# Kernel tuning notes

Hardware: AMD Instinct MI355X
Metric: run time of the kernel (lower is better)

Reference implementation:

```python
"""Hybrid streaming-encoder trunk: 4 interleaved layers with sandwich RMSNorm.

Even layers use a short gated convolution mixer (LFM2 style). Odd layers use a chunked
gMLP spatial-gating mixer. Every layer also has a 4-head cross-attention into 256 memory
tokens. Each layer's single combined input projection is partitioned into
[mixer paths | memory-attention queries | SiLU gate]. The mixer output and the memory
read are concatenated, multiplied by SiLU(gate), passed through one output projection,
post-normed, and added to the residual.

Inputs:  x (BATCH, SEQ, D_MODEL), mem (BATCH, 256, D_MODEL), plus the parameters.
Output:  (BATCH, SEQ, D_MODEL)
"""
import jax, jax.numpy as jnp
from jax import lax

D_MODEL = 4096
BATCH = 1
SEQ = 16384
DEPTH = 4

N_MIXERS = 2
N_MEM = 256
MIX_WIDTH = D_MODEL
MEM_HEADS = 4
MEM_WIDTH = MIX_WIDTH // 4
MEM_HEAD_DIM = MEM_WIDTH // MEM_HEADS
BRANCH_WIDTH = MIX_WIDTH - MEM_WIDTH
CONV_WIDTH = 3
GMLP_BLOCK = 128
GMLP_GROUPS = 8
GMLP_GROUP_DIM = BRANCH_WIDTH // GMLP_GROUPS
CONV_IN_WIDTH = 3 * BRANCH_WIDTH + MEM_WIDTH + MIX_WIDTH
GMLP_IN_WIDTH = 2 * BRANCH_WIDTH + MEM_WIDTH + MIX_WIDTH
N_CONV_LAYERS = (DEPTH + 1) // 2
N_GMLP_LAYERS = DEPTH // 2
RMS_EPS = 1e-6
LN_EPS = 1e-5


def rms_norm(x, g):
    xf = x.astype(jnp.float32)
    y = xf * lax.rsqrt(jnp.mean(xf * xf, axis=-1, keepdims=True) + RMS_EPS)
    return (y * g.astype(jnp.float32)).astype(x.dtype)


def layer_norm(x, g, b):
    xf = x.astype(jnp.float32)
    mu = jnp.mean(xf, axis=-1, keepdims=True)
    xc = xf - mu
    y = xc * lax.rsqrt(jnp.mean(xc * xc, axis=-1, keepdims=True) + LN_EPS)
    return (y * g.astype(jnp.float32) + b.astype(jnp.float32)).astype(x.dtype)


def memory_attention(q, mem, mem_g, w_kv):
    b, s, _ = q.shape
    m = mem.shape[1]
    kv = rms_norm(mem, mem_g) @ w_kv
    k, v = jnp.split(kv, 2, axis=-1)
    q = q.reshape(b, s, MEM_HEADS, MEM_HEAD_DIM)
    k = k.reshape(b, m, MEM_HEADS, MEM_HEAD_DIM)
    v = v.reshape(b, m, MEM_HEADS, MEM_HEAD_DIM)
    scores = jnp.einsum('bshd,bmhd->bhsm', q, k).astype(jnp.float32) * (MEM_HEAD_DIM ** -0.5)
    p = jax.nn.softmax(scores, axis=-1).astype(v.dtype)
    o = jnp.einsum('bhsm,bmhd->bshd', p, v)
    return o.reshape(b, s, MEM_WIDTH)


def causal_short_conv(h, w):
    s = h.shape[1]
    hp = jnp.pad(h, ((0, 0), (CONV_WIDTH - 1, 0), (0, 0)))
    out = hp[:, 0:s] * w[0]
    for k in range(1, CONV_WIDTH):
        out = out + hp[:, k:k + s] * w[k]
    return out


def conv_branch(paths, w_conv):
    b_gate, c_gate, h = jnp.split(paths, 3, axis=-1)
    return b_gate * causal_short_conv(c_gate * h, w_conv)


def gmlp_branch(paths, ln_g, ln_b, w_s, b_s):
    z = jax.nn.gelu(paths)
    u, v = jnp.split(z, 2, axis=-1)
    v = layer_norm(v, ln_g, ln_b)
    b, s, _ = v.shape
    n_blocks = s // GMLP_BLOCK
    v = v.reshape(b, n_blocks, GMLP_BLOCK, GMLP_GROUPS, GMLP_GROUP_DIM)
    mask = jnp.tril(jnp.ones((GMLP_BLOCK, GMLP_BLOCK), dtype=bool))
    w = jnp.where(mask[None], w_s, jnp.zeros_like(w_s))
    f = jnp.einsum('gts,bnsgd->bntgd', w, v) + jnp.transpose(b_s)[None, None, :, :, None]
    return u * f.reshape(b, s, BRANCH_WIDTH)


def setup_inputs(seed: int = 0) -> dict:
    key = jax.random.key(seed)
    ks = jax.random.split(key, 16)
    f32 = jnp.float32
    x = jax.random.normal(ks[0], (BATCH, SEQ, D_MODEL), f32)
    mem = jax.random.normal(ks[1], (BATCH, N_MEM, D_MODEL), f32)
    pre_norm_g = 1.0 + 0.1 * jax.random.normal(ks[2], (DEPTH, D_MODEL), f32)
    post_norm_g = 1.0 + 0.1 * jax.random.normal(ks[3], (DEPTH, D_MODEL), f32)
    mem_norm_g = 1.0 + 0.1 * jax.random.normal(ks[4], (DEPTH, D_MODEL), f32)
    w_mem_kv = jax.random.normal(ks[5], (DEPTH, D_MODEL, 2 * MEM_WIDTH), f32) * D_MODEL ** -0.5
    w_out = jax.random.normal(ks[6], (DEPTH, MIX_WIDTH, D_MODEL), f32) * MIX_WIDTH ** -0.5
    conv_w_in = jax.random.normal(ks[7], (N_CONV_LAYERS, D_MODEL, CONV_IN_WIDTH), f32) * D_MODEL ** -0.5
    conv_w = jax.random.normal(ks[8], (N_CONV_LAYERS, CONV_WIDTH, BRANCH_WIDTH), f32) * CONV_WIDTH ** -0.5
    gmlp_w_in = jax.random.normal(ks[9], (N_GMLP_LAYERS, D_MODEL, GMLP_IN_WIDTH), f32) * D_MODEL ** -0.5
    gmlp_ln_g = 1.0 + 0.1 * jax.random.normal(ks[10], (N_GMLP_LAYERS, BRANCH_WIDTH), f32)
    gmlp_ln_b = 0.02 * jax.random.normal(ks[11], (N_GMLP_LAYERS, BRANCH_WIDTH), f32)
    gmlp_w_s = jax.random.normal(ks[12], (N_GMLP_LAYERS, GMLP_GROUPS, GMLP_BLOCK, GMLP_BLOCK), f32) * GMLP_BLOCK ** -0.5
    gmlp_b_s = 1.0 + 0.1 * jax.random.normal(ks[13], (N_GMLP_LAYERS, GMLP_GROUPS, GMLP_BLOCK), f32)
    return {"x": x, "mem": mem, "pre_norm_g": pre_norm_g, "post_norm_g": post_norm_g,
            "mem_norm_g": mem_norm_g, "w_mem_kv": w_mem_kv, "w_out": w_out,
            "conv_w_in": conv_w_in, "conv_w": conv_w, "gmlp_w_in": gmlp_w_in,
            "gmlp_ln_g": gmlp_ln_g, "gmlp_ln_b": gmlp_ln_b, "gmlp_w_s": gmlp_w_s,
            "gmlp_b_s": gmlp_b_s}


def reference(x, mem, pre_norm_g, post_norm_g, mem_norm_g, w_mem_kv, w_out,
              conv_w_in, conv_w, gmlp_w_in, gmlp_ln_g, gmlp_ln_b, gmlp_w_s, gmlp_b_s):
    for i in range(DEPTH):
        h = rms_norm(x, pre_norm_g[i])
        j = i // N_MIXERS
        if i % N_MIXERS == 0:
            proj = h @ conv_w_in[j]
            paths, q, z = jnp.split(proj, [3 * BRANCH_WIDTH, 3 * BRANCH_WIDTH + MEM_WIDTH], axis=-1)
            branch = conv_branch(paths, conv_w[j])
        else:
            proj = h @ gmlp_w_in[j]
            paths, q, z = jnp.split(proj, [2 * BRANCH_WIDTH, 2 * BRANCH_WIDTH + MEM_WIDTH], axis=-1)
            branch = gmlp_branch(paths, gmlp_ln_g[j], gmlp_ln_b[j], gmlp_w_s[j], gmlp_b_s[j])
        mem_out = memory_attention(q, mem, mem_norm_g[i], w_mem_kv[i])
        y = jnp.concatenate([branch, mem_out], axis=-1) * jax.nn.silu(z)
        y = y @ w_out[i]
        x = x + rms_norm(y, post_norm_g[i])
    return x
```

## Files before the change

kernel.hip:

```cpp
#include <hip/hip_runtime.h>
#include <cstdio>
#include <cstdint>
namespace pg8 {
#define PG8_LAS __attribute__((address_space(3)))
typedef unsigned short bf16_t;
typedef short bf16x8 __attribute__((ext_vector_type(8)));
typedef float f32x4 __attribute__((ext_vector_type(4)));
typedef unsigned u32x4 __attribute__((ext_vector_type(4)));
constexpr int BM = 256, BK = 64, HALF = 128, HTB = HALF * BK * 2  , STAGE_BYTES = 8 * HTB, NXCD = 8, WGM = 8;

__host__ __device__ __forceinline__ int lds_byte(int r, int c) { const int st = (r >> 4) * 2 + (c >> 5), rr = r & 15, cc = c & 31, ob = rr * 64 + cc * 2; return st * 1024 + (ob ^ (((ob >> 9) & 1) << 5)); }
__host__ __device__ __forceinline__ void stage_rc(int b, int& R, int& C) { const int st = b / 1024, sb = b % 1024, swz = sb ^ (((sb >> 9) & 1) << 5); R = (st >> 1) * 16 + swz / 64; C = (st & 1) * 32 + (swz % 64) / 2; }
__host__ __device__ __forceinline__ int perm32(int rho) { const int n = rho >> 4, i = rho & 15; return 8 * (i >> 2) + 4 * n + (i & 3); }

struct Unit { int pm, pn; };
struct Gemm { const bf16_t* A; const bf16_t* Bt; int M, N, K; };

struct StaticOrder {
    int nM, nN, nwg, G, c;
    __host__ __device__ void init(int M, int N, int G_, int c_) { nM = M / BM; nN = N / BM; nwg = nM * nN; G = G_; c = c_; }
    __host__ __device__ bool next(int i, Unit& u) const {
        const long L = (long)i * G + c; if (L >= nwg) return false;
        int wgid = (int)L; { const int q = nwg / NXCD, r = nwg % NXCD, xcd = wgid % NXCD, off = wgid / NXCD; wgid = (xcd < r ? xcd * (q + 1) : r * (q + 1) + (xcd - r) * q) + off; }
        const int nig = WGM * nN, gid = wgid / nig, fm = gid * WGM, gsz = (nM - fm) < WGM ? (nM - fm) : WGM;
        u.pm = fm + ((wgid % nig) % gsz); u.pn = (wgid % nig) / gsz; return true;
    }
    __device__ __forceinline__ void a_ready(const Unit&) const {}
    __device__ __forceinline__ void done(const Unit&) const {}
    __device__ __forceinline__ int apm(const Unit& u) const { return u.pm; }
    __device__ __forceinline__ int bpn(const Unit& u) const { return u.pn; }
};
struct FakeOrder : StaticOrder {
    __device__ __forceinline__ int apm(const Unit&) const { return 0; }
    __device__ __forceinline__ int bpn(const Unit&) const { return 0; }
};


__device__ __forceinline__ unsigned cvt_pk_bf16(float lo, float hi) { unsigned r; asm("v_cvt_pk_bf16_f32 %0, %1, %2" : "=v"(r) : "v"(lo), "v"(hi)); return r; }
__device__ __forceinline__ float silu_f(float z) { return z * __builtin_amdgcn_rcpf(1.0f + __builtin_amdgcn_exp2f(-1.44269504f * z)); }
__device__ __forceinline__ float gelu_f(float x) { const float u = x * (0.7978845608f + 0.0356774081f * x * x); return x * __builtin_amdgcn_rcpf(1.0f + __builtin_amdgcn_exp2f(-2.88539008f * u)); }
__device__ __forceinline__ unsigned short f2bf1(float f) { unsigned u = __builtin_bit_cast(unsigned, f); return (unsigned short)((u + 0x7fffu + ((u >> 16) & 1u)) >> 16); }

struct EpiProj {
    static constexpr bool PERM = false, AFTER_DRAIN = false;
    bf16_t* base; float* vst; int gm;
    static constexpr size_t OFF_A2 = (size_t)48 << 20, OFF_Q = (size_t)96 << 20, OFF_SZ = (size_t)112 << 20;
    __device__ __forceinline__ void operator()(const f32x4 (&acc)[2][2][4][2], const Unit& u, int wr, int wc, int fr, int fq) const {
        asm volatile("" : "+v"(fr), "+v"(fq));
        const int pn = u.pn; int kind, p;
        if (gm == 0) { if (pn < 24) { kind = 0; p = pn; } else if (pn < 48) { kind = 1; p = pn - 24; } else if (pn < 52) { kind = 3; p = pn - 48; } else { kind = 4; p = pn - 52; } }
        else         { if (pn < 24) { kind = 2; p = pn; } else if (pn < 36) { kind = 5; p = pn - 24; } else if (pn < 40) { kind = 3; p = pn - 36; } else { kind = 4; p = pn - 40; } }
        const int row0 = u.pm * BM + wr * 64 + fr;
        if (kind <= 2) {
            bf16_t* O = base + ((kind == 1) ? OFF_A2 : (size_t)0); const int col0 = 128 * p + 32 * wc + 8 * fq;
#pragma unroll
            for (int ai = 0; ai < 2; ++ai)
#pragma unroll
                for (int m = 0; m < 4; ++m) { const int r = row0 + ai * HALF + m * 16;
                    f32x4 o[2];
#pragma unroll
                    for (int n = 0; n < 2; ++n) { const f32x4 a = acc[ai][0][m][n], b = acc[ai][1][m][n];
#pragma unroll
                        for (int j = 0; j < 4; ++j) o[n][j] = (kind == 0) ? a[j] * silu_f(b[j]) : (kind == 1) ? a[j] * b[j] : gelu_f(a[j]) * silu_f(b[j]); }
                    u32x4 w; w.x = cvt_pk_bf16(o[0][0], o[0][1]); w.y = cvt_pk_bf16(o[0][2], o[0][3]); w.z = cvt_pk_bf16(o[1][0], o[1][1]); w.w = cvt_pk_bf16(o[1][2], o[1][3]);
                    *(u32x4*)(O + (size_t)r * 3072 + col0) = w; }
        } else {
            bf16_t* O = base + ((kind == 3) ? OFF_Q : (kind == 4) ? OFF_SZ : OFF_A2); const int ldo = (kind == 5) ? 3072 : 1024; const int col0 = 256 * p + 32 * wc + 8 * fq;
#pragma unroll
            for (int ai = 0; ai < 2; ++ai)
#pragma unroll
                for (int m = 0; m < 4; ++m) { const int r = row0 + ai * HALF + m * 16; float s1 = 0.f, s2 = 0.f;
#pragma unroll
                    for (int bj = 0; bj < 2; ++bj) { f32x4 o[2];
#pragma unroll
                        for (int n = 0; n < 2; ++n) { const f32x4 a = acc[ai][bj][m][n];
#pragma unroll
                            for (int j = 0; j < 4; ++j) { const float v = (kind == 3) ? a[j] * 0.0625f : (kind == 4) ? silu_f(a[j]) : gelu_f(a[j]); o[n][j] = v; s1 += v; s2 += v * v; } }
                        u32x4 w; w.x = cvt_pk_bf16(o[0][0], o[0][1]); w.y = cvt_pk_bf16(o[0][2], o[0][3]); w.z = cvt_pk_bf16(o[1][0], o[1][1]); w.w = cvt_pk_bf16(o[1][2], o[1][3]);
                        *(u32x4*)(O + (size_t)r * ldo + col0 + bj * HALF) = w; }
                    if (kind == 5) { s1 += __shfl_xor(s1, 16); s1 += __shfl_xor(s1, 32); s2 += __shfl_xor(s2, 16); s2 += __shfl_xor(s2, 32);
                        if (fq == 0) { float* q = vst + ((size_t)r * 48 + p * 4 + wc) * 2; q[0] = s1; q[1] = s2; } } }
        }
    }
};
struct EpiOut {
    static constexpr bool PERM = false, AFTER_DRAIN = false;
    bf16_t* YO; float* yss;
    __device__ __forceinline__ void operator()(const f32x4 (&acc)[2][2][4][2], const Unit& u, int wr, int wc, int fr, int fq) const {
        asm volatile("" : "+v"(fr), "+v"(fq));
        const int row0 = u.pm * BM + wr * 64 + fr, col0 = 256 * u.pn + 32 * wc + 8 * fq;
#pragma unroll
        for (int ai = 0; ai < 2; ++ai)
#pragma unroll
            for (int m = 0; m < 4; ++m) { const int r = row0 + ai * HALF + m * 16; float ss = 0.f;
#pragma unroll
                for (int bj = 0; bj < 2; ++bj) { const f32x4 a = acc[ai][bj][m][0], b = acc[ai][bj][m][1];
                    ss += (a[0] * a[0] + a[1] * a[1]) + (a[2] * a[2] + a[3] * a[3]) + (b[0] * b[0] + b[1] * b[1]) + (b[2] * b[2] + b[3] * b[3]);
                    u32x4 w; w.x = cvt_pk_bf16(a[0], a[1]); w.y = cvt_pk_bf16(a[2], a[3]); w.z = cvt_pk_bf16(b[0], b[1]); w.w = cvt_pk_bf16(b[2], b[3]);
                    *(u32x4*)(YO + (size_t)r * 4096 + col0 + bj * HALF) = w; }
                ss += __shfl_xor(ss, 16); ss += __shfl_xor(ss, 32);
                if (fq == 0) yss[(size_t)r * 64 + u.pn * 4 + wc] = ss; }
    }
};
struct EpiKV {
    static constexpr bool PERM = false, AFTER_DRAIN = false;
    bf16_t* KV;
    __device__ __forceinline__ void operator()(const f32x4 (&acc)[2][2][4][2], const Unit& u, int wr, int wc, int fr, int fq) const {
        asm volatile("" : "+v"(fr), "+v"(fq));
        const int l = u.pn >> 3, t = u.pn & 7; bf16_t* base = KV + (size_t)l * (2 * 256 * 1024); const int row0 = wr * 64 + fr;
#pragma unroll
        for (int ai = 0; ai < 2; ++ai)
#pragma unroll
            for (int m = 0; m < 4; ++m) { const int r = row0 + ai * HALF + m * 16;
#pragma unroll
                for (int bj = 0; bj < 2; ++bj) { const f32x4 a = acc[ai][bj][m][0], b = acc[ai][bj][m][1];
                    if (t < 4) { u32x4 w; w.x = cvt_pk_bf16(a[0], a[1]); w.y = cvt_pk_bf16(a[2], a[3]); w.z = cvt_pk_bf16(b[0], b[1]); w.w = cvt_pk_bf16(b[2], b[3]);
                        *(u32x4*)(base + (size_t)r * 1024 + 256 * t + bj * HALF + 32 * wc + 8 * fq) = w; }
                    else { bf16_t* vt = base + 256 * 1024 + (size_t)(256 * (t - 4) + bj * HALF + 32 * wc + 8 * fq) * 256 + r;
#pragma unroll
                        for (int j = 0; j < 4; ++j) { vt[(size_t)j * 256] = f2bf1(a[j]); vt[(size_t)(4 + j) * 256] = f2bf1(b[j]); } } } }
    }
};
template <class Epi, class Sched, bool ALIGN_EPI = false, bool SP2 = false>
__device__ __forceinline__ void gemm_phase(PG8_LAS unsigned char* lds, const Gemm g, const Sched& S, const Epi& E) {
    int tid_ = threadIdx.x; asm volatile("" : "+v"(tid_));
    const int tid = tid_, wid = __builtin_amdgcn_readfirstlane(tid >> 6), lane = tid & 63, wr = wid >> 2, wc = wid & 3, fr = lane & 15, fq = lane >> 4;
    const int K = g.K, nt = K / BK;
    unsigned voffA[2], voffB[2];
#pragma unroll
    for (int i = 0; i < 2; ++i) { int R, C; stage_rc(tid * 16 + i * 8192, R, C); const int Rb = Epi::PERM ? ((R & ~31) + perm32(R & 31)) : R;
        voffA[i] = (unsigned)(R * K + C) * 2u; voffB[i] = (unsigned)(Rb * K + C) * 2u; }
    const size_t kstep = (size_t)(BK * 2);
    const size_t hstep = (size_t)HALF * K * 2;
    const size_t tstep = 2 * hstep;
    const unsigned ldsw = (unsigned)wid * 1024u;
    const int aoff = lds_byte(wr * 64 + fr, fq * 8), boff = lds_byte(wc * 32 + fr, fq * 8);
#define PG8_SA(b, h) (((b) * 2 + (h)) * HTB)
#define PG8_SB(b, h) ((4 + (b) * 2 + (h)) * HTB)
#define PG8_STAGE(bufoff, gbase, voff) do { _Pragma("unroll") for (int _i = 0; _i < 2; ++_i) \
        __builtin_amdgcn_global_load_lds((const unsigned*)((const char*)(gbase) + (voff)[_i]), (PG8_LAS unsigned*)(lds + (bufoff) + ldsw + _i * 8192), 16, 0, 0); } while (0)
#define PG8_LDA(dst, b, h) do { _Pragma("unroll") for (int m = 0; m < 4; ++m) _Pragma("unroll") for (int k = 0; k < 2; ++k) dst[m][k] = *(const PG8_LAS bf16x8*)(lds + PG8_SA(b, h) + aoff + m * 2048 + k * 1024); } while (0)
#define PG8_LDB(dst, b, h) do { _Pragma("unroll") for (int n = 0; n < 2; ++n) _Pragma("unroll") for (int k = 0; k < 2; ++k) dst[n][k] = *(const PG8_LAS bf16x8*)(lds + PG8_SB(b, h) + boff + n * 2048 + k * 1024); } while (0)
#define PG8_MMA(ai, bj, At, Bt) do { __builtin_amdgcn_s_setprio(1); _Pragma("unroll") for (int m = 0; m < 4; ++m) _Pragma("unroll") for (int n = 0; n < 2; ++n) _Pragma("unroll") for (int k = 0; k < 2; ++k) \
        acc[ai][bj][m][n] = __builtin_amdgcn_mfma_f32_16x16x32_bf16(Bt[n][k], At[m][k], acc[ai][bj][m][n], 0, 0, 0); __builtin_amdgcn_s_setprio(0); } while (0)
#define PG8_WAIT_V(n) asm volatile("s_waitcnt vmcnt(" #n ")" ::: "memory")
#define PG8_WAIT_L(n) asm volatile("s_waitcnt lgkmcnt(" #n ")" ::: "memory")
#define PG8_BAR __builtin_amdgcn_s_barrier()
#define PG8_SCHED __builtin_amdgcn_sched_barrier(0)
    Unit cur, nxt; int ui = 0;
    if (!S.next(0, cur)) return;
    f32x4 acc[2][2][4][2];
#pragma unroll
    for (int a = 0; a < 2; ++a)
#pragma unroll
        for (int b = 0; b < 2; ++b)
#pragma unroll
            for (int m = 0; m < 4; ++m)
#pragma unroll
                for (int n = 0; n < 2; ++n) acc[a][b][m][n] = (f32x4){0.f, 0.f, 0.f, 0.f};
    bf16x8 At[4][2], B0[2][2], B1[2][2];
    const char* cA = (const char*)g.A + (size_t)S.apm(cur) * tstep; const char* cB = (const char*)g.Bt + (size_t)S.bpn(cur) * tstep;
    S.a_ready(cur);
    if constexpr (SP2) {
        PG8_STAGE(PG8_SB(0, 0), cB, voffB); PG8_STAGE(PG8_SB(0, 1), cB + hstep, voffB); PG8_STAGE(PG8_SA(0, 0), cA, voffA); PG8_STAGE(PG8_SA(0, 1), cA + hstep, voffA);
        if (wr == 1) PG8_BAR;
        PG8_WAIT_V(2); PG8_BAR;
        PG8_STAGE(PG8_SB(1, 0), cB + kstep, voffB); PG8_STAGE(PG8_SA(1, 0), cA + kstep, voffA); PG8_STAGE(PG8_SB(1, 1), cB + hstep + kstep, voffB);
        PG8_WAIT_V(6); PG8_BAR;
    } else {
        PG8_STAGE(PG8_SB(0, 0), cB, voffB); PG8_STAGE(PG8_SA(0, 0), cA, voffA); PG8_STAGE(PG8_SB(0, 1), cB + hstep, voffB); PG8_STAGE(PG8_SA(0, 1), cA + hstep, voffA);
        if (wr == 1) PG8_BAR;
        PG8_WAIT_V(4); PG8_BAR;
        PG8_STAGE(PG8_SB(1, 0), cB + kstep, voffB); PG8_STAGE(PG8_SA(1, 0), cA + kstep, voffA); PG8_STAGE(PG8_SB(1, 1), cB + hstep + kstep, voffB);
        PG8_WAIT_V(6); PG8_BAR;
    }
    for (;;) {
        const bool has_next = S.next(ui + 1, nxt);
        const char* nA = has_next ? (const char*)g.A + (size_t)S.apm(nxt) * tstep : cA; const char* nB = has_next ? (const char*)g.Bt + (size_t)S.bpn(nxt) * tstep : cB;
        for (int t = 0; t < nt; t += 2) {
            const bool last = (t == nt - 2);
            const char* a1 = cA + (size_t)(t + 1) * kstep;
            const char* a2 = last ? nA : cA + (size_t)(t + 2) * kstep; const char* b2 = last ? nB : cB + (size_t)(t + 2) * kstep;
            const char* a3 = a2 + kstep; const char* b3 = b2 + kstep;
            if (last && has_next) S.a_ready(nxt);
            if constexpr (SP2) {
            PG8_LDB(B0, 0, 0); PG8_LDB(B1, 0, 1); PG8_SCHED; PG8_LDA(At, 0, 0); PG8_STAGE(PG8_SA(1, 1), a1 + hstep, voffA);
            PG8_WAIT_V(8); PG8_WAIT_L(0); PG8_BAR; PG8_MMA(0, 0, At, B0); PG8_MMA(0, 1, At, B1); PG8_BAR; PG8_SCHED;
            PG8_LDA(At, 0, 1); PG8_STAGE(PG8_SB(0, 0), b2, voffB); PG8_STAGE(PG8_SB(0, 1), b2 + hstep, voffB); PG8_STAGE(PG8_SA(0, 0), a2, voffA);
            PG8_WAIT_V(8); PG8_WAIT_L(0); PG8_BAR; PG8_MMA(1, 0, At, B0); PG8_MMA(1, 1, At, B1); PG8_BAR; PG8_SCHED;
            PG8_LDB(B0, 1, 0); PG8_LDB(B1, 1, 1); PG8_SCHED; PG8_LDA(At, 1, 0); PG8_STAGE(PG8_SA(0, 1), a2 + hstep, voffA);
            PG8_WAIT_V(8); PG8_WAIT_L(0); PG8_BAR; PG8_MMA(0, 0, At, B0); PG8_MMA(0, 1, At, B1); PG8_BAR; PG8_SCHED;
            PG8_LDA(At, 1, 1); PG8_STAGE(PG8_SB(1, 0), b3, voffB); PG8_STAGE(PG8_SB(1, 1), b3 + hstep, voffB); PG8_STAGE(PG8_SA(1, 0), a3, voffA);
            PG8_WAIT_V(8); PG8_WAIT_L(0); PG8_BAR; PG8_MMA(1, 0, At, B0); PG8_MMA(1, 1, At, B1); PG8_BAR; PG8_SCHED;
            } else {
            PG8_LDB(B0, 0, 0); PG8_SCHED; PG8_LDA(At, 0, 0); PG8_STAGE(PG8_SA(1, 1), a1 + hstep, voffA);
            PG8_WAIT_L(8); PG8_BAR; PG8_WAIT_L(0); PG8_MMA(0, 0, At, B0); PG8_BAR; PG8_SCHED;
            PG8_LDB(B1, 0, 1); PG8_STAGE(PG8_SB(0, 0), b2, voffB);
            PG8_BAR; PG8_WAIT_L(0); PG8_MMA(0, 1, At, B1); PG8_BAR;
            PG8_LDA(At, 0, 1); PG8_STAGE(PG8_SA(0, 0), a2, voffA);
            PG8_BAR; PG8_WAIT_L(0); PG8_MMA(1, 0, At, B0); PG8_BAR; PG8_SCHED;
            PG8_STAGE(PG8_SB(0, 1), b2 + hstep, voffB);
            PG8_WAIT_V(6); PG8_BAR; PG8_MMA(1, 1, At, B1); PG8_BAR;
            PG8_LDB(B0, 1, 0); PG8_SCHED; PG8_LDA(At, 1, 0); PG8_STAGE(PG8_SA(0, 1), a2 + hstep, voffA);
            PG8_WAIT_L(8); PG8_BAR; PG8_WAIT_L(0); PG8_MMA(0, 0, At, B0); PG8_BAR; PG8_SCHED;
            PG8_LDB(B1, 1, 1); PG8_STAGE(PG8_SB(1, 0), b3, voffB);
            PG8_BAR; PG8_WAIT_L(0); PG8_MMA(0, 1, At, B1); PG8_BAR;
            PG8_LDA(At, 1, 1); PG8_STAGE(PG8_SA(1, 0), a3, voffA);
            PG8_BAR; PG8_WAIT_L(0); PG8_MMA(1, 0, At, B0); PG8_BAR; PG8_SCHED;
            PG8_STAGE(PG8_SB(1, 1), b3 + hstep, voffB);
            PG8_WAIT_V(6); PG8_BAR; PG8_MMA(1, 1, At, B1); PG8_BAR;
            }
        }
        if constexpr (ALIGN_EPI) { if (wr == 0) PG8_BAR; }
        if constexpr (!Epi::AFTER_DRAIN) { E(acc, cur, wr, wc, fr, fq); S.done(cur); }
        if (!has_next) break;
#pragma unroll
        for (int a = 0; a < 2; ++a)
#pragma unroll
            for (int b = 0; b < 2; ++b)
#pragma unroll
                for (int m = 0; m < 4; ++m)
#pragma unroll
                    for (int n = 0; n < 2; ++n) acc[a][b][m][n] = (f32x4){0.f, 0.f, 0.f, 0.f};
        cur = nxt; cA = nA; cB = nB; ++ui;
        if constexpr (ALIGN_EPI) { if (wr == 1) PG8_BAR; }
    }
    PG8_WAIT_V(0);
    if constexpr (!ALIGN_EPI) { if (wr == 0) PG8_BAR; }
    PG8_BAR;
    if constexpr (Epi::AFTER_DRAIN) { E.fused(acc, cur, wr, wc, fr, fq, lds, wid, lane); S.done(cur); }
#undef PG8_SA
#undef PG8_SB
#undef PG8_STAGE
#undef PG8_LDA
#undef PG8_LDB
#undef PG8_MMA
#undef PG8_WAIT_V
#undef PG8_WAIT_L
#undef PG8_BAR
#undef PG8_SCHED
}
}

constexpr int SEQ = 16384, DM = 4096, DEPTH = 4, NMEM = 256, BRW = 3072, MEMW = 1024, NHEAD = 4, HDIM = 256;
constexpr int NIN_CONV = 14336, NIN_GMLP = 11264, NKV = 2048;
constexpr float RMS_EPS = 1e-6f, LNORM_EPS = 1e-5f;
constexpr int NWAVES = 8;
#ifndef MK_ONE_LAUNCH
#define MK_ONE_LAUNCH 1
#endif
constexpr int NPHASE = 2 + 4 * DEPTH;
#ifndef REP_P0
#define REP_P0 1
#endif
#ifndef REP_P1
#define REP_P1 1
#endif
#ifndef REP_P2
#define REP_P2 1
#endif
#ifndef REP_P3
#define REP_P3 1
#endif
#ifndef REP_KV
#define REP_KV 1
#endif
#ifndef REP_BAR
#define REP_BAR 1
#endif
#ifndef GP_ALIGN
#define GP_ALIGN true
#endif
#ifndef GP_SP2
#define GP_SP2 true
#endif
#ifndef FAKE_P3
#define FAKE_P3 0
#endif
#ifndef REP_SYNC
#define REP_SYNC 0
#endif
#ifndef GRID_PER_LAYER
#define GRID_PER_LAYER 1
#endif

constexpr size_t MiB = 1u << 20;
constexpr size_t WS_CTL = 0, CTL_ZERO_BYTES = 1 * MiB;
constexpr size_t WS_WIN = 2 * MiB;
constexpr size_t WIN_OFF0 = 0, WIN_OFF1 = 112 * MiB, WIN_OFF2 = 200 * MiB, WIN_OFF3 = 312 * MiB;
constexpr size_t WS_WOUT = WS_WIN + 400 * MiB;
constexpr size_t WS_WKV = WS_WOUT + 128 * MiB;
constexpr size_t WS_MEMB = WS_WKV + 64 * MiB;
constexpr size_t WS_KV = WS_MEMB + 2 * MiB;
constexpr size_t WS_XB = WS_KV + 4 * MiB;
constexpr size_t WS_A1 = WS_XB + 128 * MiB;
constexpr size_t WS_A2 = WS_A1 + 96 * MiB;
constexpr size_t WS_Q = WS_A2 + 96 * MiB;
constexpr size_t WS_SZ = WS_Q + 32 * MiB;
constexpr size_t WS_Y = WS_SZ + 32 * MiB;
constexpr size_t WS_YO = WS_Y + 128 * MiB;
constexpr size_t WS_RSTD = WS_YO + 128 * MiB;
constexpr size_t WS_RSTDM = WS_RSTD + 1 * MiB;
constexpr size_t WS_VST = WS_RSTDM + 1 * MiB;
constexpr size_t WS_YSS = WS_VST + 6 * MiB;
constexpr size_t WS_HN = WS_YSS + 4 * MiB;
constexpr size_t WS_END = WS_HN + 128 * MiB;
static_assert(WS_A2 - WS_A1 == 2 * pg8::EpiProj::OFF_A2 && WS_Q - WS_A1 == 2 * pg8::EpiProj::OFF_Q && WS_SZ - WS_A1 == 2 * pg8::EpiProj::OFF_SZ, "EpiProj output offsets");
constexpr int CW_BAR = 4096;

constexpr int RING_BYTES = 131072;
constexpr int LDS_BYTES = 147456;
constexpr int MISC_OFF = LDS_BYTES - 128;

#define GAS __attribute__((address_space(1)))
#define LAS __attribute__((address_space(3)))
typedef unsigned short bf16;
typedef unsigned v4u __attribute__((ext_vector_type(4)));
typedef unsigned v2u __attribute__((ext_vector_type(2)));
typedef float f32x4 __attribute__((ext_vector_type(4)));
typedef short bf16x8 __attribute__((ext_vector_type(8)));
#define LDS_WAIT() asm volatile("s_waitcnt lgkmcnt(0)" ::: "memory")
__device__ __forceinline__ unsigned f2bf(float f) { unsigned u = __builtin_bit_cast(unsigned, f); return (u + 0x7fffu + ((u >> 16) & 1u)) >> 16; }
__device__ __forceinline__ unsigned pk2(float lo, float hi) { return pg8::cvt_pk_bf16(lo, hi); }
__device__ __forceinline__ float bflo(unsigned w) { return __builtin_bit_cast(float, w << 16); }
__device__ __forceinline__ float bfhi(unsigned w) { return __builtin_bit_cast(float, w & 0xffff0000u); }
__device__ __forceinline__ float wave_sum(float v) {
#pragma unroll
    for (int o = 1; o < 64; o <<= 1) v += __shfl_xor(v, o);
    return v;
}

#define XB_TMO      128
#define XB_XCNT(j)  (256  + 64 * (j))
#define XB_XSUB(j)  (1280 + 64 * (j))
#define XB_XGEN(j)  (2304 + 64 * (j))
#define XB_TOP      3328
#define XB_TOPGEN   3392
#define XCD_BAR_WORDS 3456
#define XB_SPIN_CAP (1u << 18)

__device__ __forceinline__ unsigned xb_ld(unsigned* p)              { return __hip_atomic_load(p, __ATOMIC_RELAXED, __HIP_MEMORY_SCOPE_AGENT); }
__device__ __forceinline__ unsigned xb_add(unsigned* p, unsigned v) { return __hip_atomic_fetch_add(p, v, __ATOMIC_RELAXED, __HIP_MEMORY_SCOPE_AGENT); }
__device__ __forceinline__ unsigned xb_xcc_id() { return (unsigned)__builtin_amdgcn_s_getreg((3 << 11) | 20) & 0xFu; }
#define XB_SPIN(cond, bar) do { unsigned _sp = 0; while (cond) { __builtin_amdgcn_s_sleep(1); \
    if ((++_sp & 255u) == 0u) { if (xb_ld(&(bar)[XB_TMO])) break; if (_sp > XB_SPIN_CAP) { atomicAdd(&(bar)[XB_TMO], 1u); break; } } } } while (0)

struct XcdBarrier {
    unsigned* bar; unsigned x;
    volatile LAS unsigned* st;
};
__device__ __forceinline__ XcdBarrier xcd_barrier_post(unsigned* bar, volatile LAS unsigned* st) {
    XcdBarrier b; b.bar = bar; b.x = xb_xcc_id(); b.st = st;
    if (threadIdx.x == 0) (void)xb_add(&bar[XB_XCNT(b.x)], 1u);
    return b;
}
__device__ __forceinline__ void xcd_barrier_complete(unsigned* bar, unsigned x, unsigned& nloc, unsigned& nx) {
    const unsigned G = gridDim.x * gridDim.y * gridDim.z;
    unsigned sum, cnt, mine, sp = 0u;
    for (;;) {
        sum = 0u; cnt = 0u; mine = 0u;
#pragma unroll
        for (unsigned j = 0; j < 16; ++j) { const unsigned c = xb_ld(&bar[XB_XCNT(j)]); sum += c; cnt += (c > 0u) ? 1u : 0u; mine = (j == x) ? c : mine; }
        if (sum == G) break;
        __builtin_amdgcn_s_sleep(1);
        if ((++sp & 255u) == 0u) { if (xb_ld(&bar[XB_TMO])) break; if (sp > XB_SPIN_CAP) { atomicAdd(&bar[XB_TMO], 1u); break; } }
    }
    nloc = mine > 0u ? mine : 1u; nx = cnt > 0u ? cnt : 1u;
}
__device__ __forceinline__ void xcd_barrier(const XcdBarrier& b) {
    asm volatile("s_waitcnt vmcnt(0)" ::: "memory");
    __syncthreads();
    if (threadIdx.x == 0) {
        unsigned* bar = b.bar;
        __builtin_amdgcn_s_waitcnt(0);
        unsigned nloc = b.st[0], nx = b.st[1];
        if (nloc == 0u) { xcd_barrier_complete(bar, b.x, nloc, nx); b.st[0] = nloc; b.st[1] = nx; }
        const unsigned old = xb_add(&bar[XB_XSUB(b.x)], 1u);
        const unsigned gen = old / nloc;
        if (old + 1u == (gen + 1u) * nloc) {
            __builtin_amdgcn_fence(__ATOMIC_RELEASE, "agent");
            asm volatile("s_waitcnt vmcnt(0)" ::: "memory");
            const unsigned og = xb_add(&bar[XB_TOP], 1u);
            const unsigned tg = og / nx;
            if (og + 1u == (tg + 1u) * nx) xb_add(&bar[XB_TOPGEN], 1u);
            else XB_SPIN(xb_ld(&bar[XB_TOPGEN]) == tg, bar);
            __builtin_amdgcn_fence(__ATOMIC_ACQUIRE, "agent");
            xb_add(&bar[XB_XGEN(b.x)], 1u);
            asm volatile("s_waitcnt vmcnt(0)" ::: "memory");
        } else {
            XB_SPIN(xb_ld(&bar[XB_XGEN(b.x)]) == gen, bar);
            __builtin_amdgcn_fence(__ATOMIC_ACQUIRE, "agent");
            asm volatile("s_waitcnt vmcnt(0)" ::: "memory");
        }
    }
    __syncthreads();
}

__device__ __forceinline__ int src32_conv(int gi) { const int pn = gi >> 3, bj = (gi >> 2) & 1, wc = gi & 3;
    if (pn < 24) return (bj ? 10240 : 0) + 128 * pn + 32 * wc;
    if (pn < 48) return (bj ? 6144 : 3072) + 128 * (pn - 24) + 32 * wc;
    if (pn < 52) return 9216 + 256 * (pn - 48) + 128 * bj + 32 * wc;
    return 13312 + 256 * (pn - 52) + 128 * bj + 32 * wc; }
__device__ __forceinline__ int src32_gmlp(int gi) { const int pn = gi >> 3, bj = (gi >> 2) & 1, wc = gi & 3;
    if (pn < 24) return (bj ? 7168 : 0) + 128 * pn + 32 * wc;
    if (pn < 36) return 3072 + 256 * (pn - 24) + 128 * bj + 32 * wc;
    if (pn < 40) return 6144 + 256 * (pn - 36) + 128 * bj + 32 * wc;
    return 10240 + 256 * (pn - 40) + 128 * bj + 32 * wc; }
__device__ __forceinline__ void cvt_item(const float* W, int N, int src32, const float* gk, bf16* WT, int slot0, int k0, LAS float* scr, int lane) {
#pragma unroll 8
    for (int i = 0; i < 32; ++i) { const int kk = 2 * i + (lane >> 5); scr[kk * 33 + (lane & 31)] = W[(size_t)(k0 + kk) * N + src32 + (lane & 31)]; }
    const int c = lane & 7;
    f32x4 g0 = (f32x4){1.f, 1.f, 1.f, 1.f}, g1 = g0;
    if (gk) { g0 = *(const f32x4*)(gk + k0 + 8 * c); g1 = *(const f32x4*)(gk + k0 + 8 * c + 4); }
    LDS_WAIT(); asm volatile("" ::: "memory");
#pragma unroll
    for (int j = 0; j < 4; ++j) { const int n = (lane >> 3) + 8 * j; const LAS float* s = scr + (8 * c) * 33 + pg8::perm32(n);
        v4u o; o.x = pk2(s[0 * 33] * g0[0], s[1 * 33] * g0[1]); o.y = pk2(s[2 * 33] * g0[2], s[3 * 33] * g0[3]); o.z = pk2(s[4 * 33] * g1[0], s[5 * 33] * g1[1]); o.w = pk2(s[6 * 33] * g1[2], s[7 * 33] * g1[3]);
        *(v4u*)(WT + (size_t)(slot0 + n) * DM + k0 + 8 * c) = o; }
    LDS_WAIT(); asm volatile("" ::: "memory");
}
__device__ __forceinline__ void row_to_bf16(const float* xr, float* rms_out  , bf16* nrow, int lane) {
    f32x4 v[16]; float ss = 0.f;
#pragma unroll
    for (int i = 0; i < 8; ++i) { const int col = 512 * i + 8 * lane; const f32x4 a = *(const f32x4*)(xr + col), b = *(const f32x4*)(xr + col + 4); v[2 * i] = a; v[2 * i + 1] = b;
        ss += (a[0] * a[0] + a[1] * a[1]) + (a[2] * a[2] + a[3] * a[3]) + (b[0] * b[0] + b[1] * b[1]) + (b[2] * b[2] + b[3] * b[3]); }
    ss = wave_sum(ss);
    const float rms = sqrtf(ss * (1.0f / DM) + RMS_EPS), rs = 1.0f / rms;
    if (rms_out && lane == 0) *rms_out = rms;
#pragma unroll
    for (int i = 0; i < 8; ++i) { const int col = 512 * i + 8 * lane; const f32x4 a = v[2 * i], b = v[2 * i + 1];
        v4u n; n.x = pk2(a[0] * rs, a[1] * rs); n.y = pk2(a[2] * rs, a[3] * rs); n.z = pk2(b[0] * rs, b[1] * rs); n.w = pk2(b[2] * rs, b[3] * rs); *(v4u*)(nrow + col) = n; }
}

struct Args { const float* in[14]; float* out; unsigned char* ws; int ph_lo, ph_hi; };

__device__ __forceinline__ void p0_convert(const Args& a, unsigned char* ws, LAS unsigned char* lds, int gw, int NGW, int wave, int lane) {
    LAS float* scr = (LAS float*)(lds + wave * 16384);
    const float* x = a.in[0]; const float* mem = a.in[1]; const float* pre_g = a.in[2]; const float* mem_g = a.in[4];
    const float* w_kv = a.in[5]; const float* w_out = a.in[6]; const float* conv_w_in = a.in[7]; const float* gmlp_w_in = a.in[9];
    constexpr int I_KV = 64 * (NKV / 32), I_OUT = 64 * (DM / 32), I_CONV = 64 * (NIN_CONV / 32), I_GMLP = 64 * (NIN_GMLP / 32);
    constexpr int NITEMS = 4 * I_KV + 4 * I_OUT + 2 * I_CONV + 2 * I_GMLP;
    for (int it = gw; it < NITEMS; it += NGW) {
        int r = it; const float* W; const float* gk; bf16* WT; int N, ng, type;
        if (r < 4 * I_KV) { const int l = r / I_KV; r -= l * I_KV; W = w_kv + (size_t)l * DM * NKV; N = NKV; ng = NKV / 32; type = 2; gk = mem_g + l * DM; WT = (bf16*)(ws + WS_WKV) + (size_t)l * NKV * DM; }
        else { r -= 4 * I_KV;
            if (r < 4 * I_OUT) { const int l = r / I_OUT; r -= l * I_OUT; W = w_out + (size_t)l * DM * DM; N = DM; ng = DM / 32; type = 2; gk = nullptr; WT = (bf16*)(ws + WS_WOUT) + (size_t)l * DM * DM; }
            else { r -= 4 * I_OUT;
                if (r < 2 * I_CONV) { const int j = r / I_CONV; r -= j * I_CONV; W = conv_w_in + (size_t)j * DM * NIN_CONV; N = NIN_CONV; ng = NIN_CONV / 32; type = 0; gk = pre_g + (2 * j) * DM; WT = (bf16*)(ws + WS_WIN + (j ? WIN_OFF2 : WIN_OFF0)); }
                else { r -= 2 * I_CONV; const int j = r / I_GMLP; r -= j * I_GMLP; W = gmlp_w_in + (size_t)j * DM * NIN_GMLP; N = NIN_GMLP; ng = NIN_GMLP / 32; type = 1; gk = pre_g + (2 * j + 1) * DM; WT = (bf16*)(ws + WS_WIN + (j ? WIN_OFF3 : WIN_OFF1)); } } }
        const int kb = r / ng, gi = r - kb * ng;
        const int s32 = (type == 0) ? src32_conv(gi) : (type == 1) ? src32_gmlp(gi) : 32 * gi;
        cvt_item(W, N, s32, gk, WT, 32 * gi, 64 * kb, scr, lane);
    }
    for (int m = gw; m < SEQ; m += NGW) row_to_bf16(x + (size_t)m * DM, (float*)(ws + WS_RSTD) + m, (bf16*)(ws + WS_HN) + (size_t)m * DM, lane);
    for (int m = gw; m < NMEM; m += NGW) row_to_bf16(mem + (size_t)m * DM, nullptr, (bf16*)(ws + WS_MEMB) + (size_t)m * DM, lane);
}

constexpr int AT_LD = 264;
static_assert(256 * AT_LD * 2 <= MISC_OFF, "attention LDS map");
__device__ __forceinline__ void attn_stage(const bf16* src, size_t row_pitch, LAS unsigned char* lds, int tid_in) {
    int tid = tid_in; asm volatile("" : "+v"(tid));
    const bf16* g = src + (size_t)(tid >> 5) * row_pitch + 8 * (tid & 31);
    LAS unsigned char* l = lds + (tid >> 5) * (AT_LD * 2) + 16 * (tid & 31);
    v4u r[16];
#pragma unroll
    for (int it = 0; it < 16; ++it) r[it] = *(const v4u*)(g + (size_t)(16 * it) * row_pitch);
#pragma unroll
    for (int it = 0; it < 16; ++it) *(LAS v4u*)(l + it * (16 * AT_LD * 2)) = r[it];
}
__device__ __forceinline__ void attn_wg(const bf16* Q, const bf16* SZ, const bf16* Kl, const bf16* VTl, bf16* Y, int pb, int h, LAS unsigned char* lds, int tid) {
    const int lane = tid & 63, wave = __builtin_amdgcn_readfirstlane(tid >> 6), fr = lane & 15, fq = lane >> 4;
    const int t0 = 256 * pb + 32 * wave;
    attn_stage(Kl + HDIM * h, MEMW, lds, tid);
    const bf16* qp0 = Q + (size_t)(t0 + fr) * MEMW + HDIM * h + 8 * fq; const bf16* qp1 = qp0 + (size_t)16 * MEMW;
    bf16x8 qa = *(const bf16x8*)qp0, qb = *(const bf16x8*)qp1;
    __syncthreads();
    const LAS bf16* lrow = (const LAS bf16*)lds + (8 * (fr >> 2) + (fr & 3)) * AT_LD + 8 * fq;
    f32x4 s[2][16];
#pragma unroll
    for (int i = 0; i < 16; ++i) { s[0][i] = (f32x4){0.f, 0.f, 0.f, 0.f}; s[1][i] = s[0][i]; }
#pragma unroll 1
    for (int ks = 0; ks < 8; ++ks) {
        const int kn = (ks < 7) ? ks + 1 : 7; const bf16x8 qan = *(const bf16x8*)(qp0 + 32 * kn), qbn = *(const bf16x8*)(qp1 + 32 * kn);
#pragma unroll
        for (int g = 0; g < 8; ++g)
#pragma unroll
            for (int e = 0; e < 2; ++e) { const bf16x8 kf = *(const LAS bf16x8*)(lrow + (32 * g + 4 * e) * AT_LD + 32 * ks);
                s[0][2 * g + e] = __builtin_amdgcn_mfma_f32_16x16x32_bf16(kf, qa, s[0][2 * g + e], 0, 0, 0); s[1][2 * g + e] = __builtin_amdgcn_mfma_f32_16x16x32_bf16(kf, qb, s[1][2 * g + e], 0, 0, 0); }
        qa = qan; qb = qbn; }
    float inv[2]; bf16x8 pf[2][8];
#pragma unroll
    for (int tg = 0; tg < 2; ++tg) { float mx = s[tg][0][0];
#pragma unroll
        for (int i = 0; i < 16; ++i)
#pragma unroll
            for (int j = 0; j < 4; ++j) mx = fmaxf(mx, s[tg][i][j]);
        mx = fmaxf(mx, __shfl_xor(mx, 16)); mx = fmaxf(mx, __shfl_xor(mx, 32));
        float sum = 0.f; const float mxl = mx * 1.44269504f;
#pragma unroll
        for (int i = 0; i < 16; ++i)
#pragma unroll
            for (int j = 0; j < 4; ++j) { const float p = __builtin_amdgcn_exp2f(s[tg][i][j] * 1.44269504f - mxl); s[tg][i][j] = p; sum += p; }
        sum += __shfl_xor(sum, 16); sum += __shfl_xor(sum, 32); inv[tg] = 1.0f / sum;
#pragma unroll
        for (int g = 0; g < 8; ++g) { v4u w; w.x = pk2(s[tg][2 * g][0], s[tg][2 * g][1]); w.y = pk2(s[tg][2 * g][2], s[tg][2 * g][3]); w.z = pk2(s[tg][2 * g + 1][0], s[tg][2 * g + 1][1]); w.w = pk2(s[tg][2 * g + 1][2], s[tg][2 * g + 1][3]);
            pf[tg][g] = __builtin_bit_cast(bf16x8, w); } }
    __syncthreads();
    attn_stage(VTl + (size_t)HDIM * h * NMEM, NMEM, lds, tid);
    __syncthreads();
#pragma unroll 1
    for (int db2 = 0; db2 < 8; ++db2) { f32x4 o[2][2];
#pragma unroll
        for (int tg = 0; tg < 2; ++tg) { o[tg][0] = (f32x4){0.f, 0.f, 0.f, 0.f}; o[tg][1] = o[tg][0]; }
#pragma unroll
        for (int ks2 = 0; ks2 < 8; ++ks2)
#pragma unroll
            for (int e = 0; e < 2; ++e) { const bf16x8 vf = *(const LAS bf16x8*)(lrow + (32 * db2 + 4 * e) * AT_LD + 32 * ks2);
                o[0][e] = __builtin_amdgcn_mfma_f32_16x16x32_bf16(vf, pf[0][ks2], o[0][e], 0, 0, 0); o[1][e] = __builtin_amdgcn_mfma_f32_16x16x32_bf16(vf, pf[1][ks2], o[1][e], 0, 0, 0); }
#pragma unroll
        for (int tg = 0; tg < 2; ++tg) { const size_t t = (size_t)(t0 + 16 * tg + fr); const int col = HDIM * h + 32 * db2 + 8 * fq; const float iv = inv[tg];
            const v4u z = *(const v4u*)(SZ + t * MEMW + col);
            v4u w; w.x = pk2(o[tg][0][0] * iv * bflo(z.x), o[tg][0][1] * iv * bfhi(z.x)); w.y = pk2(o[tg][0][2] * iv * bflo(z.y), o[tg][0][3] * iv * bfhi(z.y));
            w.z = pk2(o[tg][1][0] * iv * bflo(z.z), o[tg][1][1] * iv * bfhi(z.z)); w.w = pk2(o[tg][1][2] * iv * bflo(z.w), o[tg][1][3] * iv * bfhi(z.w));
            *(v4u*)(Y + t * DM + BRW + col) = w; } }
    __syncthreads();
}

constexpr int CONV_ROWS = 16;
__device__ __forceinline__ void conv_rows(const bf16* GZ, const bf16* CH, const float* cw  , bf16* Y, int t0, int cs, int lane) {
    const int c = 512 * cs + 8 * lane;
    float w0[8], w1[8], w2[8], p2[8], p1[8];
    { const f32x4 a = *(const f32x4*)(cw + c), b = *(const f32x4*)(cw + c + 4), d = *(const f32x4*)(cw + BRW + c), e = *(const f32x4*)(cw + BRW + c + 4), f = *(const f32x4*)(cw + 2 * BRW + c), g = *(const f32x4*)(cw + 2 * BRW + c + 4);
#pragma unroll
      for (int i = 0; i < 4; ++i) { w0[i] = a[i]; w0[4 + i] = b[i]; w1[i] = d[i]; w1[4 + i] = e[i]; w2[i] = f[i]; w2[4 + i] = g[i]; } }
    if (t0 >= 2) { const v4u u2 = *(const v4u*)(CH + (size_t)(t0 - 2) * BRW + c), u1 = *(const v4u*)(CH + (size_t)(t0 - 1) * BRW + c);
        p2[0] = bflo(u2.x); p2[1] = bfhi(u2.x); p2[2] = bflo(u2.y); p2[3] = bfhi(u2.y); p2[4] = bflo(u2.z); p2[5] = bfhi(u2.z); p2[6] = bflo(u2.w); p2[7] = bfhi(u2.w);
        p1[0] = bflo(u1.x); p1[1] = bfhi(u1.x); p1[2] = bflo(u1.y); p1[3] = bfhi(u1.y); p1[4] = bflo(u1.z); p1[5] = bfhi(u1.z); p1[6] = bflo(u1.w); p1[7] = bfhi(u1.w); }
    else {
#pragma unroll
        for (int i = 0; i < 8; ++i) { p2[i] = 0.f; p1[i] = 0.f; } }
#pragma unroll 4
    for (int t = t0; t < t0 + CONV_ROWS; ++t) {
        const v4u uc = *(const v4u*)(CH + (size_t)t * BRW + c), ug = *(const v4u*)(GZ + (size_t)t * BRW + c);
        float cu[8], gz[8], o[8];
        cu[0] = bflo(uc.x); cu[1] = bfhi(uc.x); cu[2] = bflo(uc.y); cu[3] = bfhi(uc.y); cu[4] = bflo(uc.z); cu[5] = bfhi(uc.z); cu[6] = bflo(uc.w); cu[7] = bfhi(uc.w);
        gz[0] = bflo(ug.x); gz[1] = bfhi(ug.x); gz[2] = bflo(ug.y); gz[3] = bfhi(ug.y); gz[4] = bflo(ug.z); gz[5] = bfhi(ug.z); gz[6] = bflo(ug.w); gz[7] = bfhi(ug.w);
#pragma unroll
        for (int i = 0; i < 8; ++i) { o[i] = gz[i] * (w0[i] * p2[i] + w1[i] * p1[i] + w2[i] * cu[i]); p2[i] = p1[i]; p1[i] = cu[i]; }
        v4u w; w.x = pk2(o[0], o[1]); w.y = pk2(o[2], o[3]); w.z = pk2(o[4], o[5]); w.w = pk2(o[6], o[7]);
        *(v4u*)(Y + (size_t)t * DM + c) = w; }
}

constexpr int SP_LD = 136;
constexpr int SP_WL = 0, SP_VTL = 128 * SP_LD * 2, SP_MU = SP_VTL + 384 * SP_LD * 2, SP_RS = SP_MU + 512, SP_END = SP_RS + 512;
static_assert(SP_END <= MISC_OFF, "spatial LDS map");
__device__ __forceinline__ void spatial_unit(const bf16* VG, const bf16* UZ, const float* vst, const float* Wg, const float* bsg, const float* lng, const float* lnb, bf16* Y, int nb, int g, LAS unsigned char* lds, int tid) {
    LAS bf16* WL = (LAS bf16*)(lds + SP_WL); LAS bf16* VTL = (LAS bf16*)(lds + SP_VTL); LAS float* MU = (LAS float*)(lds + SP_MU); LAS float* RS = (LAS float*)(lds + SP_RS);
    const int lane = tid & 63, wave = __builtin_amdgcn_readfirstlane(tid >> 6), fr = lane & 15, fq = lane >> 4;
    if (tid < 128) { const float* q = vst + (size_t)(128 * nb + tid) * 96; float s1 = 0.f, s2 = 0.f;
#pragma unroll 8
        for (int k = 0; k < 48; ++k) { s1 += q[2 * k]; s2 += q[2 * k + 1]; }
        const float mu = s1 * (1.0f / BRW), var = s2 * (1.0f / BRW) - mu * mu; MU[tid] = mu; RS[tid] = 1.0f / sqrtf(var + LNORM_EPS); }
    { const int t = tid >> 2, s0 = (tid & 3) * 32;
#pragma unroll
        for (int q = 0; q < 4; ++q) { const int sb = s0 + 8 * q; const f32x4 a = *(const f32x4*)(Wg + t * 128 + sb), b = *(const f32x4*)(Wg + t * 128 + sb + 4);
            float v[8] = {a[0], a[1], a[2], a[3], b[0], b[1], b[2], b[3]};
#pragma unroll
            for (int e = 0; e < 8; ++e) v[e] = (sb + e <= t) ? v[e] : 0.f;
            v4u o; o.x = pk2(v[0], v[1]); o.y = pk2(v[2], v[3]); o.z = pk2(v[4], v[5]); o.w = pk2(v[6], v[7]);
            *(LAS v4u*)(WL + t * SP_LD + sb) = o; } }
    __syncthreads();
    { const int s = (lane & 31) + 32 * (wave & 3); const float mu = MU[s], rs = RS[s];
#pragma unroll 4
        for (int it = 0; it < 12; ++it) { const int c = 8 * ((lane >> 5) + 2 * (wave >> 2) + 4 * it);
            const v4u u = *(const v4u*)(VG + (size_t)(128 * nb + s) * BRW + 384 * g + c);
            const f32x4 g0 = *(const f32x4*)(lng + 384 * g + c), g1 = *(const f32x4*)(lng + 384 * g + c + 4), b0 = *(const f32x4*)(lnb + 384 * g + c), b1 = *(const f32x4*)(lnb + 384 * g + c + 4);
            float v[8] = {bflo(u.x), bfhi(u.x), bflo(u.y), bfhi(u.y), bflo(u.z), bfhi(u.z), bflo(u.w), bfhi(u.w)};
#pragma unroll
            for (int e = 0; e < 8; ++e) { const float gg = e < 4 ? g0[e & 3] : g1[e & 3], bb = e < 4 ? b0[e & 3] : b1[e & 3]; VTL[(c + e) * SP_LD + s] = (bf16)f2bf((v[e] - mu) * rs * gg + bb); } } }
    __syncthreads();
    const int th = wave >> 2, d0w = 96 * (wave & 3);
    f32x4 acc[4][3][2];
#pragma unroll
    for (int i = 0; i < 4; ++i)
#pragma unroll
        for (int dp = 0; dp < 3; ++dp) { acc[i][dp][0] = (f32x4){0.f, 0.f, 0.f, 0.f}; acc[i][dp][1] = (f32x4){0.f, 0.f, 0.f, 0.f}; }
#pragma unroll
    for (int i = 0; i < 4; ++i) { const int tb = th ? ((i == 0) ? 1 : (i == 1) ? 2 : (i == 2) ? 5 : 6) : ((i == 0) ? 0 : (i == 1) ? 3 : (i == 2) ? 4 : 7); const int kmax = tb >> 1;
#pragma unroll
        for (int ks = 0; ks < 4; ++ks) if (ks <= kmax) {
            const bf16x8 bw = *(const LAS bf16x8*)(WL + (16 * tb + fr) * SP_LD + 32 * ks + 8 * fq);
#pragma unroll
            for (int dp = 0; dp < 3; ++dp)
#pragma unroll
                for (int e = 0; e < 2; ++e) { const bf16x8 av = *(const LAS bf16x8*)(VTL + (d0w + 32 * dp + 8 * (fr >> 2) + 4 * e + (fr & 3)) * SP_LD + 32 * ks + 8 * fq);
                    acc[i][dp][e] = __builtin_amdgcn_mfma_f32_16x16x32_bf16(av, bw, acc[i][dp][e], 0, 0, 0); } } }
#pragma unroll
    for (int i = 0; i < 4; ++i) { const int tb = th ? ((i == 0) ? 1 : (i == 1) ? 2 : (i == 2) ? 5 : 6) : ((i == 0) ? 0 : (i == 1) ? 3 : (i == 2) ? 4 : 7);
        const int tl = 16 * tb + fr; const float bs = bsg[tl]; const size_t row = (size_t)(128 * nb + tl);
#pragma unroll
        for (int dp = 0; dp < 3; ++dp) { const int d = 384 * g + d0w + 32 * dp + 8 * fq; const v4u u = *(const v4u*)(UZ + row * BRW + d);
            const f32x4 f0 = acc[i][dp][0] + bs, f1 = acc[i][dp][1] + bs;
            v4u w; w.x = pk2(bflo(u.x) * f0[0], bfhi(u.x) * f0[1]); w.y = pk2(bflo(u.y) * f0[2], bfhi(u.y) * f0[3]); w.z = pk2(bflo(u.z) * f1[0], bfhi(u.z) * f1[1]); w.w = pk2(bflo(u.w) * f1[2], bfhi(u.w) * f1[3]);
            *(v4u*)(Y + row * DM + d) = w; } }
    __syncthreads();
}

__device__ __forceinline__ void p4_rows(const bf16* YO, const float* yss, const float* gpost, bf16* HN, float* rmsv, float* out, bool last, int m0, int nrows, int lane) {
    for (int m = m0; m < m0 + nrows; ++m) {
        const float tot = wave_sum(yss[(size_t)m * 64 + lane]); const float rsy = 1.0f / sqrtf(tot * (1.0f / DM) + RMS_EPS); const float rmo = rmsv[m];
        float ss = 0.f; float xn[8][8];
#pragma unroll
        for (int i = 0; i < 8; ++i) { const int col = 512 * i + 8 * lane;
            const v4u yo = *(const v4u*)(YO + (size_t)m * DM + col), hb = *(const v4u*)(HN + (size_t)m * DM + col); const f32x4 g0 = *(const f32x4*)(gpost + col) * rsy, g1 = *(const f32x4*)(gpost + col + 4) * rsy;
            xn[i][0] = bflo(hb.x) * rmo + bflo(yo.x) * g0[0]; xn[i][1] = bfhi(hb.x) * rmo + bfhi(yo.x) * g0[1]; xn[i][2] = bflo(hb.y) * rmo + bflo(yo.y) * g0[2]; xn[i][3] = bfhi(hb.y) * rmo + bfhi(yo.y) * g0[3];
            xn[i][4] = bflo(hb.z) * rmo + bflo(yo.z) * g1[0]; xn[i][5] = bfhi(hb.z) * rmo + bfhi(yo.z) * g1[1]; xn[i][6] = bflo(hb.w) * rmo + bflo(yo.w) * g1[2]; xn[i][7] = bfhi(hb.w) * rmo + bfhi(yo.w) * g1[3];
#pragma unroll
            for (int e = 0; e < 8; ++e) ss += xn[i][e] * xn[i][e];
            if (last) { *(f32x4*)(out + (size_t)m * DM + col) = (f32x4){xn[i][0], xn[i][1], xn[i][2], xn[i][3]}; *(f32x4*)(out + (size_t)m * DM + col + 4) = (f32x4){xn[i][4], xn[i][5], xn[i][6], xn[i][7]}; } }
        if (!last) { ss = wave_sum(ss); const float rmn = sqrtf(ss * (1.0f / DM) + RMS_EPS), rs = 1.0f / rmn;
            if (lane == 0) rmsv[m] = rmn;
#pragma unroll
            for (int i = 0; i < 8; ++i) { const int col = 512 * i + 8 * lane;
                v4u w; w.x = pk2(xn[i][0] * rs, xn[i][1] * rs); w.y = pk2(xn[i][2] * rs, xn[i][3] * rs); w.z = pk2(xn[i][4] * rs, xn[i][5] * rs); w.w = pk2(xn[i][6] * rs, xn[i][7] * rs); *(v4u*)(HN + (size_t)m * DM + col) = w; } }
    }
}

constexpr int CW_TEAM = 8192;
constexpr int CW_TMO = 64;
__device__ __forceinline__ void team_barrier(unsigned* ctl, int tm, unsigned gen, int nbr) {
    asm volatile("s_waitcnt vmcnt(0)" ::: "memory");
    __syncthreads();
    if (threadIdx.x == 0) {
        __builtin_amdgcn_fence(__ATOMIC_RELEASE, "agent");
        asm volatile("s_waitcnt vmcnt(0)" ::: "memory");
        unsigned* mine = ctl + CW_TEAM + 64 * tm; unsigned* other = ctl + CW_TEAM + 64 * (nbr >= 0 ? nbr : tm);
        (void)xb_add(mine, 1u);
        const unsigned want = 4u * gen; unsigned sp = 0u;
        while (xb_ld(mine) < want || xb_ld(other) < want) { __builtin_amdgcn_s_sleep(1);
            if ((++sp & 255u) == 0u) { if (xb_ld(ctl + CW_TMO)) break; if (sp > XB_SPIN_CAP) { atomicAdd(ctl + CW_TMO, 1u); break; } } }
        __builtin_amdgcn_fence(__ATOMIC_ACQUIRE, "agent");
        asm volatile("s_waitcnt vmcnt(0)" ::: "memory");
    }
    __syncthreads();
}

__global__ void __launch_bounds__(NWAVES * 64, 2) mk_fwd(Args args) {
    extern __shared__ __attribute__((aligned(16))) unsigned char lds_raw[];
    LAS unsigned char* lds = (LAS unsigned char*)lds_raw;
    const int G = gridDim.x, NGW = G * NWAVES;
    unsigned char* ws = args.ws;
    const int lo = args.ph_lo, hi = args.ph_hi;
    if (threadIdx.x < 32) ((LAS unsigned*)(lds + MISC_OFF))[threadIdx.x] = 0u;
    __syncthreads();
    XcdBarrier bar; bar.bar = (unsigned*)(ws + WS_CTL) + CW_BAR; bar.x = 0; bar.st = (volatile LAS unsigned*)(lds + MISC_OFF);
    if (hi - lo > 1) bar = xcd_barrier_post((unsigned*)(ws + WS_CTL) + CW_BAR, (volatile LAS unsigned*)(lds + MISC_OFF));
#define IN(k) (lo <= (k) && (k) < hi)
#define OPAQUE_IDS() int tid_ = threadIdx.x; asm volatile("" : "+v"(tid_)); const int tid = tid_, lane = tid & 63, wave = __builtin_amdgcn_readfirstlane(tid >> 6); int bx_ = blockIdx.x; asm volatile("" : "+s"(bx_)); const int gw = bx_ * NWAVES + wave; (void)gw; (void)lane
#define SEAM(k) do { if (IN(k) && IN((k) + 1)) for (int rb_ = 0; rb_ < REP_BAR; ++rb_) xcd_barrier(bar); } while (0)

    bf16* const A1 = (bf16*)(ws + WS_A1); bf16* const A2 = (bf16*)(ws + WS_A2); bf16* const QB = (bf16*)(ws + WS_Q); bf16* const SZ = (bf16*)(ws + WS_SZ);
    bf16* const YB = (bf16*)(ws + WS_Y); bf16* const YO = (bf16*)(ws + WS_YO); bf16* const KVB = (bf16*)(ws + WS_KV);
    float* const VST = (float*)(ws + WS_VST); float* const YSS = (float*)(ws + WS_YSS); bf16* const HN = (bf16*)(ws + WS_HN);

    if (IN(0)) { for (int rep = 0; rep < REP_P0; ++rep) { OPAQUE_IDS(); p0_convert(args, ws, lds, gw, NGW, wave, lane); } }
    SEAM(0);
    if (IN(1)) for (int rep = 0; rep < REP_KV; ++rep) {
        pg8::Gemm g{(const bf16*)(ws + WS_MEMB), (const bf16*)(ws + WS_WKV), NMEM, DEPTH * NKV, DM}; pg8::StaticOrder S; S.init(NMEM, DEPTH * NKV, G, (int)blockIdx.x);
        pg8::EpiKV E{KVB};
        pg8::gemm_phase<pg8::EpiKV, pg8::StaticOrder, GP_ALIGN, GP_SP2>(lds, g, S, E);
    }
    SEAM(1);
    unsigned* const ctl = (unsigned*)(ws + WS_CTL);
    for (int L = 0; L < DEPTH; ++L) {
        const int k0 = 2 + 4 * L, gm = L & 1, jj = L >> 1;
        if (IN(k0)) for (int rep = 0; rep < REP_P1; ++rep) {
            const size_t woff = (L == 0) ? WIN_OFF0 : (L == 1) ? WIN_OFF1 : (L == 2) ? WIN_OFF2 : WIN_OFF3; const int nin = gm ? NIN_GMLP : NIN_CONV;
            pg8::Gemm g{HN, (const bf16*)(ws + WS_WIN + woff), SEQ, nin, DM}; pg8::StaticOrder S; S.init(SEQ, nin, G, (int)blockIdx.x);
            pg8::EpiProj E{A1, VST, gm};
            pg8::gemm_phase<pg8::EpiProj, pg8::StaticOrder, GP_ALIGN, GP_SP2>(lds, g, S, E);
            if (REP_SYNC && rep + 1 < REP_P1) xcd_barrier(bar);
        }
        { OPAQUE_IDS(); const int tm = 8 * (bx_ & 7) + ((bx_ >> 3) & 7); team_barrier(ctl, tm, 4 * L + 1, (gm == 0 && tm > 0) ? tm - 1 : -1); }
        if (IN(k0 + 1)) for (int rep = 0; rep < REP_P2; ++rep) { OPAQUE_IDS(); const int tm = 8 * (bx_ & 7) + ((bx_ >> 3) & 7), km = bx_ >> 6;
            const bf16* Kl = KVB + (size_t)L * (2 * 256 * 1024); const bf16* VTl = Kl + 256 * 1024;
            if (gm) {
                const float* ws_w = args.in[12] + (size_t)jj * 8 * 128 * 128; const float* bs = args.in[13] + (size_t)jj * 8 * 128; const float* lng = args.in[10] + (size_t)jj * BRW; const float* lnb = args.in[11] + (size_t)jj * BRW;
                for (int i = 0; i < 4; ++i) { const int un = 4 * km + i, nb = 2 * tm + (un >> 3), gg = un & 7;
                    spatial_unit(A2, A1, VST, ws_w + (size_t)gg * 128 * 128, bs + gg * 128, lng, lnb, YB, nb, gg, lds, tid); }
            } else {
                const float* cw = args.in[8] + (size_t)jj * 3 * BRW;
                for (int task = wave; task < (64 / CONV_ROWS) * 6; task += NWAVES) { const int rc = task / 6, cs = task - 6 * rc; conv_rows(A1, A2, cw, YB, 256 * tm + 64 * km + CONV_ROWS * rc, cs, lane); }
            }
            attn_wg(QB, SZ, Kl, VTl, YB, tm, km, lds, tid);
        }
        { OPAQUE_IDS(); const int tm = 8 * (bx_ & 7) + ((bx_ >> 3) & 7); team_barrier(ctl, tm, 4 * L + 2, -1); }
        if (IN(k0 + 2)) for (int rep = 0; rep < REP_P3; ++rep) {
            pg8::Gemm g{YB, (const bf16*)(ws + WS_WOUT) + (size_t)L * DM * DM, SEQ, DM, DM}; pg8::StaticOrder S; S.init(SEQ, DM, G, (int)blockIdx.x);
            pg8::EpiOut E{YO, YSS};
            if (FAKE_P3) { pg8::FakeOrder SF; SF.init(SEQ, DM, G, (int)blockIdx.x); pg8::gemm_phase<pg8::EpiOut, pg8::FakeOrder, GP_ALIGN, GP_SP2>(lds, g, SF, E); }
            pg8::gemm_phase<pg8::EpiOut, pg8::StaticOrder, GP_ALIGN, GP_SP2>(lds, g, S, E);
            if (REP_SYNC && rep + 1 < REP_P3) xcd_barrier(bar);
        }
        { OPAQUE_IDS(); const int tm = 8 * (bx_ & 7) + ((bx_ >> 3) & 7); team_barrier(ctl, tm, 4 * L + 3, -1); }
        if (IN(k0 + 3)) { OPAQUE_IDS(); const int tm = 8 * (bx_ & 7) + ((bx_ >> 3) & 7), km = bx_ >> 6;
            p4_rows(YO, YSS, args.in[3] + (size_t)L * DM, HN, (float*)(ws + WS_RSTD), args.out, L == DEPTH - 1, 256 * tm + 64 * km + 8 * wave, 8, lane); }
        if (L < DEPTH - 1) { OPAQUE_IDS(); const int tm = 8 * (bx_ & 7) + ((bx_ >> 3) & 7); team_barrier(ctl, tm, 4 * L + 4, -1); if (GRID_PER_LAYER) xcd_barrier(bar); }
    }
#undef IN
#undef SEAM
}

extern "C" void kernel_launch(void* const* d_in, const int* in_sizes, int n_in, void* d_out, int out_size, void* d_ws, size_t ws_size, hipStream_t stream) {
    static int grid = 0;
    if (grid == 0) {
        if (n_in != 14 || in_sizes[0] != SEQ * DM || out_size != SEQ * DM || ws_size < WS_END) { fprintf(stderr, "kernel_launch: unexpected shapes / workspace (n_in %d, in0 %d, out %d, ws %zu, need %zu); nothing launched\n", n_in, n_in > 0 ? in_sizes[0] : -1, out_size, ws_size, (size_t)WS_END); grid = -1; return; }
        int dev = 0, cus = 0, per_cu = 0;
        if (hipGetDevice(&dev) != hipSuccess || hipDeviceGetAttribute(&cus, hipDeviceAttributeMultiprocessorCount, dev) != hipSuccess) { grid = -1; return; }
        if (hipFuncSetAttribute((const void*)mk_fwd, hipFuncAttributeMaxDynamicSharedMemorySize, LDS_BYTES) != hipSuccess) { fprintf(stderr, "kernel_launch: hipFuncSetAttribute failed\n"); grid = -1; return; }
        if (hipOccupancyMaxActiveBlocksPerMultiprocessor(&per_cu, (const void*)mk_fwd, NWAVES * 64, LDS_BYTES) != hipSuccess || per_cu < 1) { fprintf(stderr, "kernel_launch: occupancy query says %d\n", per_cu); }
        (void)hipGetLastError();
        grid = cus;
    }
    if (grid < 0) return;
    if (hipMemsetAsync((char*)d_ws + WS_CTL, 0, CTL_ZERO_BYTES, stream) != hipSuccess) return;
    Args a{};
    for (int i = 0; i < 14; ++i) a.in[i] = (const float*)d_in[i];
    a.out = (float*)d_out; a.ws = (unsigned char*)d_ws;
#if MK_ONE_LAUNCH
    a.ph_lo = 0; a.ph_hi = NPHASE;
    hipLaunchKernelGGL(mk_fwd, dim3(grid), dim3(NWAVES * 64), LDS_BYTES, stream, a);
#else
    for (int k = 0; k < NPHASE; ++k) { a.ph_lo = k; a.ph_hi = k + 1; hipLaunchKernelGGL(mk_fwd, dim3(grid), dim3(NWAVES * 64), LDS_BYTES, stream, a); }
#endif
}
```

Measured before the change: 8.482 ms.

## Fuse short conv into projection epilogue, split weight conversion, prefetch attention operands

The conv-layer projection epilogue now computes the gated conv output directly. It uses DPP row shifts across the accumulator tile and writes Y straight away. Only the tile-boundary halo rows are stored, and a small fixup pass in phase 2 patches them. This removes the A1/A2 intermediate round trip and the separate conv pass. Weight conversion is also split: KV weights are converted first, and the remaining conversions are pulled from an atomic work queue after the KV GEMM. In attention, Q loads are prefetched deeper and SZ gate loads are software-prefetched. Several repetition/TLB-warm probe macros were added but are disabled by default. The risks are boundary-fixup ordering across teams and added epilogue register pressure.

```diff
diff --git a/kernel.hip b/kernel.hip
--- a/kernel.hip
+++ b/kernel.hip
@@ -41,17 +41,42 @@
 __device__ __forceinline__ float gelu_f(float x) { const float u = x * (0.7978845608f + 0.0356774081f * x * x); return x * __builtin_amdgcn_rcpf(1.0f + __builtin_amdgcn_exp2f(-2.88539008f * u)); }
 __device__ __forceinline__ unsigned short f2bf1(float f) { unsigned u = __builtin_bit_cast(unsigned, f); return (unsigned short)((u + 0x7fffu + ((u >> 16) & 1u)) >> 16); }
 
+template <int CTRL> __device__ __forceinline__ float dpp_keep(float old, float src) {
+    return __builtin_bit_cast(float, __builtin_amdgcn_update_dpp(__builtin_bit_cast(int, old), __builtin_bit_cast(int, src), CTRL, 0xf, 0xf, false)); }
 struct EpiProj {
     static constexpr bool PERM = false, AFTER_DRAIN = false;
-    bf16_t* base; float* vst; int gm;
+    bf16_t* base; float* vst; int gm; bf16_t* Y; const float* cw; float* cht; float* gzh;
     static constexpr size_t OFF_A2 = (size_t)48 << 20, OFF_Q = (size_t)96 << 20, OFF_SZ = (size_t)112 << 20;
     __device__ __forceinline__ void operator()(const f32x4 (&acc)[2][2][4][2], const Unit& u, int wr, int wc, int fr, int fq) const {
         asm volatile("" : "+v"(fr), "+v"(fq));
         const int pn = u.pn; int kind, p;
-        if (gm == 0) { if (pn < 24) { kind = 0; p = pn; } else if (pn < 48) { kind = 1; p = pn - 24; } else if (pn < 52) { kind = 3; p = pn - 48; } else { kind = 4; p = pn - 52; } }
+        if (gm == 0) { if (pn < 48) { kind = 6; p = pn; } else if (pn < 52) { kind = 3; p = pn - 48; } else { kind = 4; p = pn - 52; } }
         else         { if (pn < 24) { kind = 2; p = pn; } else if (pn < 36) { kind = 5; p = pn - 24; } else if (pn < 40) { kind = 3; p = pn - 36; } else { kind = 4; p = pn - 40; } }
         const int row0 = u.pm * BM + wr * 64 + fr;
-        if (kind <= 2) {
+        if (kind == 6) {
+            const int c0 = 64 * p + 16 * wc + 4 * fq;
+            const f32x4 w0 = *(const f32x4*)(cw + c0), w1 = *(const f32x4*)(cw + 3072 + c0), w2 = *(const f32x4*)(cw + 2 * 3072 + c0);
+#pragma unroll
+            for (int ai = 0; ai < 2; ++ai) { f32x4 chp = (f32x4){0.f, 0.f, 0.f, 0.f};
+#pragma unroll
+                for (int m = 0; m < 4; ++m) { const int r = row0 + ai * HALF + m * 16;
+                    const f32x4 bv = acc[ai][0][m][0], cv = acc[ai][0][m][1], hv = acc[ai][1][m][0], zv = acc[ai][1][m][1];
+                    f32x4 ch, gz, o;
+#pragma unroll
+                    for (int j = 0; j < 4; ++j) { ch[j] = cv[j] * hv[j]; gz[j] = bv[j] * silu_f(zv[j]); }
+#pragma unroll
+                    for (int j = 0; j < 4; ++j) {
+                        const float p1 = dpp_keep<0x111>(dpp_keep<0x121>(0.f, chp[j]), ch[j]);
+                        const float p2 = dpp_keep<0x112>(dpp_keep<0x122>(0.f, chp[j]), ch[j]);
+                        o[j] = gz[j] * (w0[j] * p2 + w1[j] * p1 + w2[j] * ch[j]); }
+                    typedef unsigned u32x2 __attribute__((ext_vector_type(2)));
+                    u32x2 w; w.x = cvt_pk_bf16(o[0], o[1]); w.y = cvt_pk_bf16(o[2], o[3]);
+                    *(u32x2*)(Y + (size_t)r * 4096 + c0) = w;
+                    const int gr = (u.pm * 4 + ai * 2 + wr);
+                    if (m == 0 && fr < 2) *(f32x4*)(gzh + ((size_t)gr * 2 + fr) * 3072 + c0) = gz;
+                    if (m == 3 && fr >= 14) *(f32x4*)(cht + ((size_t)gr * 2 + (fr - 14)) * 3072 + c0) = ch;
+                    chp = ch; } }
+        } else if (kind <= 2) {
             bf16_t* O = base + ((kind == 1) ? OFF_A2 : (size_t)0); const int col0 = 128 * p + 32 * wc + 8 * fq;
 #pragma unroll
             for (int ai = 0; ai < 2; ++ai)
@@ -262,6 +287,21 @@
 #ifndef REP_P3
 #define REP_P3 1
 #endif
+#ifndef REP_P2G
+#define REP_P2G 1
+#endif
+#ifndef REP_ATT
+#define REP_ATT 1
+#endif
+#ifndef TLB_WARM
+#define TLB_WARM 0
+#endif
+#ifndef REP_ALL
+#define REP_ALL 1
+#endif
+#ifndef REP_P4
+#define REP_P4 1
+#endif
 #ifndef REP_KV
 #define REP_KV 1
 #endif
@@ -304,7 +344,9 @@
 constexpr size_t WS_VST = WS_RSTDM + 1 * MiB;
 constexpr size_t WS_YSS = WS_VST + 6 * MiB;
 constexpr size_t WS_HN = WS_YSS + 4 * MiB;
-constexpr size_t WS_END = WS_HN + 128 * MiB;
+constexpr size_t WS_CHT = WS_HN + 128 * MiB;
+constexpr size_t WS_GZH = WS_CHT + 12 * MiB;
+constexpr size_t WS_END = WS_GZH + 12 * MiB;
 static_assert(WS_A2 - WS_A1 == 2 * pg8::EpiProj::OFF_A2 && WS_Q - WS_A1 == 2 * pg8::EpiProj::OFF_Q && WS_SZ - WS_A1 == 2 * pg8::EpiProj::OFF_SZ, "EpiProj output offsets");
 constexpr int CW_BAR = 4096;
 
@@ -396,25 +438,25 @@
     __syncthreads();
 }
 
-__device__ __forceinline__ int src32_conv(int gi) { const int pn = gi >> 3, bj = (gi >> 2) & 1, wc = gi & 3;
-    if (pn < 24) return (bj ? 10240 : 0) + 128 * pn + 32 * wc;
-    if (pn < 48) return (bj ? 6144 : 3072) + 128 * (pn - 24) + 32 * wc;
-    if (pn < 52) return 9216 + 256 * (pn - 48) + 128 * bj + 32 * wc;
-    return 13312 + 256 * (pn - 52) + 128 * bj + 32 * wc; }
+__device__ __forceinline__ void src_conv(int gi, int& sa, int& sb, bool& perm) { const int pn = gi >> 3, bj = (gi >> 2) & 1, wc = gi & 3;
+    if (pn < 48) { sa = (bj ? 6144 : 0) + 64 * pn + 16 * wc; sb = (bj ? 10240 : 3072) + 64 * pn + 16 * wc; perm = false; return; }
+    const int s32 = (pn < 52) ? 9216 + 256 * (pn - 48) + 128 * bj + 32 * wc : 13312 + 256 * (pn - 52) + 128 * bj + 32 * wc;
+    sa = s32; sb = s32 + 16; perm = true; }
 __device__ __forceinline__ int src32_gmlp(int gi) { const int pn = gi >> 3, bj = (gi >> 2) & 1, wc = gi & 3;
     if (pn < 24) return (bj ? 7168 : 0) + 128 * pn + 32 * wc;
     if (pn < 36) return 3072 + 256 * (pn - 24) + 128 * bj + 32 * wc;
     if (pn < 40) return 6144 + 256 * (pn - 36) + 128 * bj + 32 * wc;
     return 10240 + 256 * (pn - 40) + 128 * bj + 32 * wc; }
-__device__ __forceinline__ void cvt_item(const float* W, int N, int src32, const float* gk, bf16* WT, int slot0, int k0, LAS float* scr, int lane) {
+__device__ __forceinline__ void cvt_item(const float* W, int N, int sa, int sb, bool perm, const float* gk, bf16* WT, int slot0, int k0, LAS float* scr, int lane) {
+    const int l31 = lane & 31, scol = (l31 < 16) ? sa + l31 : sb + l31 - 16;
 #pragma unroll 8
-    for (int i = 0; i < 32; ++i) { const int kk = 2 * i + (lane >> 5); scr[kk * 33 + (lane & 31)] = W[(size_t)(k0 + kk) * N + src32 + (lane & 31)]; }
+    for (int i = 0; i < 32; ++i) { const int kk = 2 * i + (lane >> 5); scr[kk * 33 + l31] = W[(size_t)(k0 + kk) * N + scol]; }
     const int c = lane & 7;
     f32x4 g0 = (f32x4){1.f, 1.f, 1.f, 1.f}, g1 = g0;
     if (gk) { g0 = *(const f32x4*)(gk + k0 + 8 * c); g1 = *(const f32x4*)(gk + k0 + 8 * c + 4); }
     LDS_WAIT(); asm volatile("" ::: "memory");
 #pragma unroll
-    for (int j = 0; j < 4; ++j) { const int n = (lane >> 3) + 8 * j; const LAS float* s = scr + (8 * c) * 33 + pg8::perm32(n);
+    for (int j = 0; j < 4; ++j) { const int n = (lane >> 3) + 8 * j; const LAS float* s = scr + (8 * c) * 33 + (perm ? pg8::perm32(n) : n);
         v4u o; o.x = pk2(s[0 * 33] * g0[0], s[1 * 33] * g0[1]); o.y = pk2(s[2 * 33] * g0[2], s[3 * 33] * g0[3]); o.z = pk2(s[4 * 33] * g1[0], s[5 * 33] * g1[1]); o.w = pk2(s[6 * 33] * g1[2], s[7 * 33] * g1[3]);
         *(v4u*)(WT + (size_t)(slot0 + n) * DM + k0 + 8 * c) = o; }
     LDS_WAIT(); asm volatile("" ::: "memory");
@@ -434,26 +476,35 @@
 
 struct Args { const float* in[14]; float* out; unsigned char* ws; int ph_lo, ph_hi; };
 
-__device__ __forceinline__ void p0_convert(const Args& a, unsigned char* ws, LAS unsigned char* lds, int gw, int NGW, int wave, int lane) {
+constexpr int I_KV = 64 * (NKV / 32), I_OUT = 64 * (DM / 32), I_CONV = 64 * (NIN_CONV / 32), I_GMLP = 64 * (NIN_GMLP / 32);
+constexpr int NITEMS = 4 * I_KV + 4 * I_OUT + 2 * I_CONV + 2 * I_GMLP;
+__device__ __forceinline__ void p0_item(const Args& a, unsigned char* ws, LAS float* scr, int it, int lane) {
+    const float* pre_g = a.in[2]; const float* mem_g = a.in[4]; const float* w_kv = a.in[5]; const float* w_out = a.in[6]; const float* conv_w_in = a.in[7]; const float* gmlp_w_in = a.in[9];
+    int r = it; const float* W; const float* gk; bf16* WT; int N, ng, type;
+    if (r < 4 * I_KV) { const int l = r / I_KV; r -= l * I_KV; W = w_kv + (size_t)l * DM * NKV; N = NKV; ng = NKV / 32; type = 2; gk = mem_g + l * DM; WT = (bf16*)(ws + WS_WKV) + (size_t)l * NKV * DM; }
+    else { r -= 4 * I_KV;
+        if (r < 4 * I_OUT) { const int l = r / I_OUT; r -= l * I_OUT; W = w_out + (size_t)l * DM * DM; N = DM; ng = DM / 32; type = 2; gk = nullptr; WT = (bf16*)(ws + WS_WOUT) + (size_t)l * DM * DM; }
+        else { r -= 4 * I_OUT;
+            if (r < 2 * I_CONV) { const int j = r / I_CONV; r -= j * I_CONV; W = conv_w_in + (size_t)j * DM * NIN_CONV; N = NIN_CONV; ng = NIN_CONV / 32; type = 0; gk = pre_g + (2 * j) * DM; WT = (bf16*)(ws + WS_WIN + (j ? WIN_OFF2 : WIN_OFF0)); }
+            else { r -= 2 * I_CONV; const int j = r / I_GMLP; r -= j * I_GMLP; W = gmlp_w_in + (size_t)j * DM * NIN_GMLP; N = NIN_GMLP; ng = NIN_GMLP / 32; type = 1; gk = pre_g + (2 * j + 1) * DM; WT = (bf16*)(ws + WS_WIN + (j ? WIN_OFF3 : WIN_OFF1)); } } }
+    const int kb = r / ng, gi = r - kb * ng;
+    int sa, sb; bool perm = true;
+    if (type == 0) src_conv(gi, sa, sb, perm); else { sa = (type == 1) ? src32_gmlp(gi) : 32 * gi; sb = sa + 16; }
+    cvt_item(W, N, sa, sb, perm, gk, WT, 32 * gi, 64 * kb, scr, lane);
+}
+__device__ __forceinline__ void p0a_convert(const Args& a, unsigned char* ws, LAS unsigned char* lds, int gw, int NGW, int wave, int lane) {
     LAS float* scr = (LAS float*)(lds + wave * 16384);
-    const float* x = a.in[0]; const float* mem = a.in[1]; const float* pre_g = a.in[2]; const float* mem_g = a.in[4];
-    const float* w_kv = a.in[5]; const float* w_out = a.in[6]; const float* conv_w_in = a.in[7]; const float* gmlp_w_in = a.in[9];
-    constexpr int I_KV = 64 * (NKV / 32), I_OUT = 64 * (DM / 32), I_CONV = 64 * (NIN_CONV / 32), I_GMLP = 64 * (NIN_GMLP / 32);
-    constexpr int NITEMS = 4 * I_KV + 4 * I_OUT + 2 * I_CONV + 2 * I_GMLP;
-    for (int it = gw; it < NITEMS; it += NGW) {
-        int r = it; const float* W; const float* gk; bf16* WT; int N, ng, type;
-        if (r < 4 * I_KV) { const int l = r / I_KV; r -= l * I_KV; W = w_kv + (size_t)l * DM * NKV; N = NKV; ng = NKV / 32; type = 2; gk = mem_g + l * DM; WT = (bf16*)(ws + WS_WKV) + (size_t)l * NKV * DM; }
-        else { r -= 4 * I_KV;
-            if (r < 4 * I_OUT) { const int l = r / I_OUT; r -= l * I_OUT; W = w_out + (size_t)l * DM * DM; N = DM; ng = DM / 32; type = 2; gk = nullptr; WT = (bf16*)(ws + WS_WOUT) + (size_t)l * DM * DM; }
-            else { r -= 4 * I_OUT;
-                if (r < 2 * I_CONV) { const int j = r / I_CONV; r -= j * I_CONV; W = conv_w_in + (size_t)j * DM * NIN_CONV; N = NIN_CONV; ng = NIN_CONV / 32; type = 0; gk = pre_g + (2 * j) * DM; WT = (bf16*)(ws + WS_WIN + (j ? WIN_OFF2 : WIN_OFF0)); }
-                else { r -= 2 * I_CONV; const int j = r / I_GMLP; r -= j * I_GMLP; W = gmlp_w_in + (size_t)j * DM * NIN_GMLP; N = NIN_GMLP; ng = NIN_GMLP / 32; type = 1; gk = pre_g + (2 * j + 1) * DM; WT = (bf16*)(ws + WS_WIN + (j ? WIN_OFF3 : WIN_OFF1)); } } }
-        const int kb = r / ng, gi = r - kb * ng;
-        const int s32 = (type == 0) ? src32_conv(gi) : (type == 1) ? src32_gmlp(gi) : 32 * gi;
-        cvt_item(W, N, s32, gk, WT, 32 * gi, 64 * kb, scr, lane);
-    }
-    for (int m = gw; m < SEQ; m += NGW) row_to_bf16(x + (size_t)m * DM, (float*)(ws + WS_RSTD) + m, (bf16*)(ws + WS_HN) + (size_t)m * DM, lane);
-    for (int m = gw; m < NMEM; m += NGW) row_to_bf16(mem + (size_t)m * DM, nullptr, (bf16*)(ws + WS_MEMB) + (size_t)m * DM, lane);
+    for (int it = gw; it < 4 * I_KV; it += NGW) p0_item(a, ws, scr, it, lane);
+    for (int m = gw; m < NMEM; m += NGW) row_to_bf16(a.in[1] + (size_t)m * DM, nullptr, (bf16*)(ws + WS_MEMB) + (size_t)m * DM, lane);
+}
+constexpr int CW_Q0 = 96;
+__device__ __forceinline__ void p0b_convert(const Args& a, unsigned char* ws, LAS unsigned char* lds, int gw, int NGW, int wave, int lane) {
+    LAS float* scr = (LAS float*)(lds + wave * 16384);
+    unsigned* q = (unsigned*)(ws + WS_CTL) + CW_Q0;
+    for (;;) { unsigned b = 0u; if (lane == 0) b = __hip_atomic_fetch_add(q, 16u, __ATOMIC_RELAXED, __HIP_MEMORY_SCOPE_AGENT);
+        const int base = 4 * I_KV + (int)__builtin_amdgcn_readfirstlane(b); if (base >= NITEMS) break;
+        for (int i = 0; i < 16; ++i) if (base + i < NITEMS) p0_item(a, ws, scr, base + i, lane); }
+    for (int m = gw; m < SEQ; m += NGW) row_to_bf16(a.in[0] + (size_t)m * DM, (float*)(ws + WS_RSTD) + m, (bf16*)(ws + WS_HN) + (size_t)m * DM, lane);
 }
 
 constexpr int AT_LD = 264;
@@ -473,7 +524,7 @@
     const int t0 = 256 * pb + 32 * wave;
     attn_stage(Kl + HDIM * h, MEMW, lds, tid);
     const bf16* qp0 = Q + (size_t)(t0 + fr) * MEMW + HDIM * h + 8 * fq; const bf16* qp1 = qp0 + (size_t)16 * MEMW;
-    bf16x8 qa = *(const bf16x8*)qp0, qb = *(const bf16x8*)qp1;
+    bf16x8 qa = *(const bf16x8*)qp0, qb = *(const bf16x8*)qp1, qa1 = *(const bf16x8*)(qp0 + 32), qb1 = *(const bf16x8*)(qp1 + 32), qa2 = *(const bf16x8*)(qp0 + 64), qb2 = *(const bf16x8*)(qp1 + 64);
     __syncthreads();
     const LAS bf16* lrow = (const LAS bf16*)lds + (8 * (fr >> 2) + (fr & 3)) * AT_LD + 8 * fq;
     f32x4 s[2][16];
@@ -481,13 +532,13 @@
     for (int i = 0; i < 16; ++i) { s[0][i] = (f32x4){0.f, 0.f, 0.f, 0.f}; s[1][i] = s[0][i]; }
 #pragma unroll 1
     for (int ks = 0; ks < 8; ++ks) {
-        const int kn = (ks < 7) ? ks + 1 : 7; const bf16x8 qan = *(const bf16x8*)(qp0 + 32 * kn), qbn = *(const bf16x8*)(qp1 + 32 * kn);
+        const int kn = (ks < 5) ? ks + 3 : 7; const bf16x8 qan = *(const bf16x8*)(qp0 + 32 * kn), qbn = *(const bf16x8*)(qp1 + 32 * kn);
 #pragma unroll
         for (int g = 0; g < 8; ++g)
 #pragma unroll
             for (int e = 0; e < 2; ++e) { const bf16x8 kf = *(const LAS bf16x8*)(lrow + (32 * g + 4 * e) * AT_LD + 32 * ks);
                 s[0][2 * g + e] = __builtin_amdgcn_mfma_f32_16x16x32_bf16(kf, qa, s[0][2 * g + e], 0, 0, 0); s[1][2 * g + e] = __builtin_amdgcn_mfma_f32_16x16x32_bf16(kf, qb, s[1][2 * g + e], 0, 0, 0); }
-        qa = qan; qb = qbn; }
+        qa = qa1; qb = qb1; qa1 = qa2; qb1 = qb2; qa2 = qan; qb2 = qbn; }
     float inv[2]; bf16x8 pf[2][8];
 #pragma unroll
     for (int tg = 0; tg < 2; ++tg) { float mx = s[tg][0][0];
@@ -508,8 +559,11 @@
     __syncthreads();
     attn_stage(VTl + (size_t)HDIM * h * NMEM, NMEM, lds, tid);
     __syncthreads();
+    const bf16* szp0 = SZ + (size_t)(t0 + fr) * MEMW + HDIM * h + 8 * fq; const bf16* szp1 = szp0 + (size_t)16 * MEMW;
+    v4u z0 = *(const v4u*)szp0, z1 = *(const v4u*)szp1;
 #pragma unroll 1
     for (int db2 = 0; db2 < 8; ++db2) { f32x4 o[2][2];
+        const int dn = (db2 < 7) ? db2 + 1 : 7; const v4u z0n = *(const v4u*)(szp0 + 32 * dn), z1n = *(const v4u*)(szp1 + 32 * dn);
 #pragma unroll
         for (int tg = 0; tg < 2; ++tg) { o[tg][0] = (f32x4){0.f, 0.f, 0.f, 0.f}; o[tg][1] = o[tg][0]; }
 #pragma unroll
@@ -519,36 +573,37 @@
                 o[0][e] = __builtin_amdgcn_mfma_f32_16x16x32_bf16(vf, pf[0][ks2], o[0][e], 0, 0, 0); o[1][e] = __builtin_amdgcn_mfma_f32_16x16x32_bf16(vf, pf[1][ks2], o[1][e], 0, 0, 0); }
 #pragma unroll
         for (int tg = 0; tg < 2; ++tg) { const size_t t = (size_t)(t0 + 16 * tg + fr); const int col = HDIM * h + 32 * db2 + 8 * fq; const float iv = inv[tg];
-            const v4u z = *(const v4u*)(SZ + t * MEMW + col);
+            const v4u z = tg ? z1 : z0;
             v4u w; w.x = pk2(o[tg][0][0] * iv * bflo(z.x), o[tg][0][1] * iv * bfhi(z.x)); w.y = pk2(o[tg][0][2] * iv * bflo(z.y), o[tg][0][3] * iv * bfhi(z.y));
             w.z = pk2(o[tg][1][0] * iv * bflo(z.z), o[tg][1][1] * iv * bfhi(z.z)); w.w = pk2(o[tg][1][2] * iv * bflo(z.w), o[tg][1][3] * iv * bfhi(z.w));
-            *(v4u*)(Y + t * DM + BRW + col) = w; } }
+            *(v4u*)(Y + t * DM + BRW + col) = w; }
+        z0 = z0n; z1 = z1n; }
     __syncthreads();
 }
 
 constexpr int CONV_ROWS = 16;
 __device__ __forceinline__ void conv_rows(const bf16* GZ, const bf16* CH, const float* cw  , bf16* Y, int t0, int cs, int lane) {
     const int c = 512 * cs + 8 * lane;
+    const int th = (t0 >= 2) ? t0 - 2 : 0; const float hz = (t0 >= 2) ? 1.f : 0.f;
+    v4u uc[CONV_ROWS + 2], ug[CONV_ROWS];
+    uc[0] = *(const v4u*)(CH + (size_t)th * BRW + c); uc[1] = *(const v4u*)(CH + (size_t)(th + 1) * BRW + c);
+#pragma unroll
+    for (int r = 0; r < CONV_ROWS; ++r) { uc[r + 2] = *(const v4u*)(CH + (size_t)(t0 + r) * BRW + c); ug[r] = *(const v4u*)(GZ + (size_t)(t0 + r) * BRW + c); }
     float w0[8], w1[8], w2[8], p2[8], p1[8];
     { const f32x4 a = *(const f32x4*)(cw + c), b = *(const f32x4*)(cw + c + 4), d = *(const f32x4*)(cw + BRW + c), e = *(const f32x4*)(cw + BRW + c + 4), f = *(const f32x4*)(cw + 2 * BRW + c), g = *(const f32x4*)(cw + 2 * BRW + c + 4);
 #pragma unroll
       for (int i = 0; i < 4; ++i) { w0[i] = a[i]; w0[4 + i] = b[i]; w1[i] = d[i]; w1[4 + i] = e[i]; w2[i] = f[i]; w2[4 + i] = g[i]; } }
-    if (t0 >= 2) { const v4u u2 = *(const v4u*)(CH + (size_t)(t0 - 2) * BRW + c), u1 = *(const v4u*)(CH + (size_t)(t0 - 1) * BRW + c);
-        p2[0] = bflo(u2.x); p2[1] = bfhi(u2.x); p2[2] = bflo(u2.y); p2[3] = bfhi(u2.y); p2[4] = bflo(u2.z); p2[5] = bfhi(u2.z); p2[6] = bflo(u2.w); p2[7] = bfhi(u2.w);
-        p1[0] = bflo(u1.x); p1[1] = bfhi(u1.x); p1[2] = bflo(u1.y); p1[3] = bfhi(u1.y); p1[4] = bflo(u1.z); p1[5] = bfhi(u1.z); p1[6] = bflo(u1.w); p1[7] = bfhi(u1.w); }
-    else {
-#pragma unroll
-        for (int i = 0; i < 8; ++i) { p2[i] = 0.f; p1[i] = 0.f; } }
-#pragma unroll 4
-    for (int t = t0; t < t0 + CONV_ROWS; ++t) {
-        const v4u uc = *(const v4u*)(CH + (size_t)t * BRW + c), ug = *(const v4u*)(GZ + (size_t)t * BRW + c);
+    p2[0] = bflo(uc[0].x) * hz; p2[1] = bfhi(uc[0].x) * hz; p2[2] = bflo(uc[0].y) * hz; p2[3] = bfhi(uc[0].y) * hz; p2[4] = bflo(uc[0].z) * hz; p2[5] = bfhi(uc[0].z) * hz; p2[6] = bflo(uc[0].w) * hz; p2[7] = bfhi(uc[0].w) * hz;
+    p1[0] = bflo(uc[1].x) * hz; p1[1] = bfhi(uc[1].x) * hz; p1[2] = bflo(uc[1].y) * hz; p1[3] = bfhi(uc[1].y) * hz; p1[4] = bflo(uc[1].z) * hz; p1[5] = bfhi(uc[1].z) * hz; p1[6] = bflo(uc[1].w) * hz; p1[7] = bfhi(uc[1].w) * hz;
+#pragma unroll
+    for (int r = 0; r < CONV_ROWS; ++r) { const v4u u = uc[r + 2], q = ug[r];
         float cu[8], gz[8], o[8];
-        cu[0] = bflo(uc.x); cu[1] = bfhi(uc.x); cu[2] = bflo(uc.y); cu[3] = bfhi(uc.y); cu[4] = bflo(uc.z); cu[5] = bfhi(uc.z); cu[6] = bflo(uc.w); cu[7] = bfhi(uc.w);
-        gz[0] = bflo(ug.x); gz[1] = bfhi(ug.x); gz[2] = bflo(ug.y); gz[3] = bfhi(ug.y); gz[4] = bflo(ug.z); gz[5] = bfhi(ug.z); gz[6] = bflo(ug.w); gz[7] = bfhi(ug.w);
+        cu[0] = bflo(u.x); cu[1] = bfhi(u.x); cu[2] = bflo(u.y); cu[3] = bfhi(u.y); cu[4] = bflo(u.z); cu[5] = bfhi(u.z); cu[6] = bflo(u.w); cu[7] = bfhi(u.w);
+        gz[0] = bflo(q.x); gz[1] = bfhi(q.x); gz[2] = bflo(q.y); gz[3] = bfhi(q.y); gz[4] = bflo(q.z); gz[5] = bfhi(q.z); gz[6] = bflo(q.w); gz[7] = bfhi(q.w);
 #pragma unroll
         for (int i = 0; i < 8; ++i) { o[i] = gz[i] * (w0[i] * p2[i] + w1[i] * p1[i] + w2[i] * cu[i]); p2[i] = p1[i]; p1[i] = cu[i]; }
         v4u w; w.x = pk2(o[0], o[1]); w.y = pk2(o[2], o[3]); w.z = pk2(o[4], o[5]); w.w = pk2(o[6], o[7]);
-        *(v4u*)(Y + (size_t)t * DM + c) = w; }
+        *(v4u*)(Y + (size_t)(t0 + r) * DM + c) = w; }
 }
 
 constexpr int SP_LD = 136;
@@ -557,10 +612,14 @@
 __device__ __forceinline__ void spatial_unit(const bf16* VG, const bf16* UZ, const float* vst, const float* Wg, const float* bsg, const float* lng, const float* lnb, bf16* Y, int nb, int g, LAS unsigned char* lds, int tid) {
     LAS bf16* WL = (LAS bf16*)(lds + SP_WL); LAS bf16* VTL = (LAS bf16*)(lds + SP_VTL); LAS float* MU = (LAS float*)(lds + SP_MU); LAS float* RS = (LAS float*)(lds + SP_RS);
     const int lane = tid & 63, wave = __builtin_amdgcn_readfirstlane(tid >> 6), fr = lane & 15, fq = lane >> 4;
-    if (tid < 128) { const float* q = vst + (size_t)(128 * nb + tid) * 96; float s1 = 0.f, s2 = 0.f;
-#pragma unroll 8
-        for (int k = 0; k < 48; ++k) { s1 += q[2 * k]; s2 += q[2 * k + 1]; }
-        const float mu = s1 * (1.0f / BRW), var = s2 * (1.0f / BRW) - mu * mu; MU[tid] = mu; RS[tid] = 1.0f / sqrtf(var + LNORM_EPS); }
+    { const int row = tid >> 2, part = tid & 3; const float* q = vst + (size_t)(128 * nb + row) * 96 + 24 * part; float s1 = 0.f, s2 = 0.f;
+        f32x4 pq[6];
+#pragma unroll
+        for (int k = 0; k < 6; ++k) pq[k] = *(const f32x4*)(q + 4 * k);
+#pragma unroll
+        for (int k = 0; k < 6; ++k) { s1 += pq[k][0] + pq[k][2]; s2 += pq[k][1] + pq[k][3]; }
+        s1 += __shfl_xor(s1, 1); s1 += __shfl_xor(s1, 2); s2 += __shfl_xor(s2, 1); s2 += __shfl_xor(s2, 2);
+        if (part == 0) { const float mu = s1 * (1.0f / BRW), var = s2 * (1.0f / BRW) - mu * mu; MU[row] = mu; RS[row] = 1.0f / sqrtf(var + LNORM_EPS); } }
     { const int t = tid >> 2, s0 = (tid & 3) * 32;
 #pragma unroll
         for (int q = 0; q < 4; ++q) { const int sb = s0 + 8 * q; const f32x4 a = *(const f32x4*)(Wg + t * 128 + sb), b = *(const f32x4*)(Wg + t * 128 + sb + 4);
@@ -571,7 +630,7 @@
             *(LAS v4u*)(WL + t * SP_LD + sb) = o; } }
     __syncthreads();
     { const int s = (lane & 31) + 32 * (wave & 3); const float mu = MU[s], rs = RS[s];
-#pragma unroll 4
+#pragma unroll
         for (int it = 0; it < 12; ++it) { const int c = 8 * ((lane >> 5) + 2 * (wave >> 2) + 4 * it);
             const v4u u = *(const v4u*)(VG + (size_t)(128 * nb + s) * BRW + 384 * g + c);
             const f32x4 g0 = *(const f32x4*)(lng + 384 * g + c), g1 = *(const f32x4*)(lng + 384 * g + c + 4), b0 = *(const f32x4*)(lnb + 384 * g + c), b1 = *(const f32x4*)(lnb + 384 * g + c + 4);
@@ -606,7 +665,7 @@
     __syncthreads();
 }
 
-__device__ __forceinline__ void p4_rows(const bf16* YO, const float* yss, const float* gpost, bf16* HN, float* rmsv, float* out, bool last, int m0, int nrows, int lane) {
+__device__ __forceinline__ void p4_rows(const bf16* YO, const float* yss, const float* gpost, bf16* HN, float* rmsv, bf16* HNw, float* rmsw, float* out, bool last, int m0, int nrows, int lane) {
     for (int m = m0; m < m0 + nrows; ++m) {
         const float tot = wave_sum(yss[(size_t)m * 64 + lane]); const float rsy = 1.0f / sqrtf(tot * (1.0f / DM) + RMS_EPS); const float rmo = rmsv[m];
         float ss = 0.f; float xn[8][8];
@@ -619,10 +678,10 @@
             for (int e = 0; e < 8; ++e) ss += xn[i][e] * xn[i][e];
             if (last) { *(f32x4*)(out + (size_t)m * DM + col) = (f32x4){xn[i][0], xn[i][1], xn[i][2], xn[i][3]}; *(f32x4*)(out + (size_t)m * DM + col + 4) = (f32x4){xn[i][4], xn[i][5], xn[i][6], xn[i][7]}; } }
         if (!last) { ss = wave_sum(ss); const float rmn = sqrtf(ss * (1.0f / DM) + RMS_EPS), rs = 1.0f / rmn;
-            if (lane == 0) rmsv[m] = rmn;
+            if (lane == 0) rmsw[m] = rmn;
 #pragma unroll
             for (int i = 0; i < 8; ++i) { const int col = 512 * i + 8 * lane;
-                v4u w; w.x = pk2(xn[i][0] * rs, xn[i][1] * rs); w.y = pk2(xn[i][2] * rs, xn[i][3] * rs); w.z = pk2(xn[i][4] * rs, xn[i][5] * rs); w.w = pk2(xn[i][6] * rs, xn[i][7] * rs); *(v4u*)(HN + (size_t)m * DM + col) = w; } }
+                v4u w; w.x = pk2(xn[i][0] * rs, xn[i][1] * rs); w.y = pk2(xn[i][2] * rs, xn[i][3] * rs); w.z = pk2(xn[i][4] * rs, xn[i][5] * rs); w.w = pk2(xn[i][6] * rs, xn[i][7] * rs); *(v4u*)(HNw + (size_t)m * DM + col) = w; } }
     }
 }
 
@@ -663,12 +722,24 @@
     bf16* const YB = (bf16*)(ws + WS_Y); bf16* const YO = (bf16*)(ws + WS_YO); bf16* const KVB = (bf16*)(ws + WS_KV);
     float* const VST = (float*)(ws + WS_VST); float* const YSS = (float*)(ws + WS_YSS); bf16* const HN = (bf16*)(ws + WS_HN);
 
-    if (IN(0)) { for (int rep = 0; rep < REP_P0; ++rep) { OPAQUE_IDS(); p0_convert(args, ws, lds, gw, NGW, wave, lane); } }
+    if (TLB_WARM) {
+        const unsigned idx = (blockIdx.x >> 3) * (NWAVES * 64) + threadIdx.x, nthr = (G >> 3) * (NWAVES * 64); unsigned acc = 0u;
+        const size_t szs[8] = {(size_t)SEQ * DM * 4, (size_t)DEPTH * DM * NKV * 4, (size_t)DEPTH * DM * DM * 4, (size_t)2 * DM * NIN_CONV * 4, (size_t)2 * DM * NIN_GMLP * 4, (size_t)WS_END, (size_t)SEQ * DM * 4, (size_t)NMEM * DM * 4};
+        const unsigned char* ptrs[8] = {(const unsigned char*)args.in[0], (const unsigned char*)args.in[5], (const unsigned char*)args.in[6], (const unsigned char*)args.in[7], (const unsigned char*)args.in[9], (const unsigned char*)ws, (const unsigned char*)args.out, (const unsigned char*)args.in[1]};
+#pragma unroll
+        for (int r = 0; r < 8; ++r) for (size_t pg = idx; pg < (szs[r] >> 16); pg += nthr) acc += *(const volatile unsigned*)(ptrs[r] + (pg << 16));
+        asm volatile("" :: "v"(acc));
+    }
+    for (int ra = 0; ra < REP_ALL; ++ra) {
+    if (ra) xcd_barrier(bar);
+    if (IN(0)) { for (int rep = 0; rep < REP_P0; ++rep) { OPAQUE_IDS(); p0a_convert(args, ws, lds, gw, NGW, wave, lane); } }
     SEAM(0);
-    if (IN(1)) for (int rep = 0; rep < REP_KV; ++rep) {
+    if (IN(1)) {
+        for (int rep = 0; rep < REP_KV; ++rep) {
         pg8::Gemm g{(const bf16*)(ws + WS_MEMB), (const bf16*)(ws + WS_WKV), NMEM, DEPTH * NKV, DM}; pg8::StaticOrder S; S.init(NMEM, DEPTH * NKV, G, (int)blockIdx.x);
         pg8::EpiKV E{KVB};
-        pg8::gemm_phase<pg8::EpiKV, pg8::StaticOrder, GP_ALIGN, GP_SP2>(lds, g, S, E);
+        pg8::gemm_phase<pg8::EpiKV, pg8::StaticOrder, GP_ALIGN, GP_SP2>(lds, g, S, E); }
+        { OPAQUE_IDS(); p0b_convert(args, ws, lds, gw, NGW, wave, lane); }
     }
     SEAM(1);
     unsigned* const ctl = (unsigned*)(ws + WS_CTL);
@@ -677,24 +748,30 @@
         if (IN(k0)) for (int rep = 0; rep < REP_P1; ++rep) {
             const size_t woff = (L == 0) ? WIN_OFF0 : (L == 1) ? WIN_OFF1 : (L == 2) ? WIN_OFF2 : WIN_OFF3; const int nin = gm ? NIN_GMLP : NIN_CONV;
             pg8::Gemm g{HN, (const bf16*)(ws + WS_WIN + woff), SEQ, nin, DM}; pg8::StaticOrder S; S.init(SEQ, nin, G, (int)blockIdx.x);
-            pg8::EpiProj E{A1, VST, gm};
+            pg8::EpiProj E{A1, VST, gm, YB, args.in[8] + (size_t)jj * 3 * BRW, (float*)(ws + WS_CHT) + (size_t)jj * 256 * 2 * BRW, (float*)(ws + WS_GZH) + (size_t)jj * 256 * 2 * BRW};
             pg8::gemm_phase<pg8::EpiProj, pg8::StaticOrder, GP_ALIGN, GP_SP2>(lds, g, S, E);
             if (REP_SYNC && rep + 1 < REP_P1) xcd_barrier(bar);
         }
-        { OPAQUE_IDS(); const int tm = 8 * (bx_ & 7) + ((bx_ >> 3) & 7); team_barrier(ctl, tm, 4 * L + 1, (gm == 0 && tm > 0) ? tm - 1 : -1); }
-        if (IN(k0 + 1)) for (int rep = 0; rep < REP_P2; ++rep) { OPAQUE_IDS(); const int tm = 8 * (bx_ & 7) + ((bx_ >> 3) & 7), km = bx_ >> 6;
+        { OPAQUE_IDS(); const int tm = 8 * (bx_ & 7) + ((bx_ >> 3) & 7); team_barrier(ctl, tm, 15 * ra + 4 * L + 1, (gm == 0 && tm > 0) ? tm - 1 : -1); }
+        if (IN(k0 + 1)) for (int rep = 0; rep < (gm ? REP_P2G : REP_P2); ++rep) { OPAQUE_IDS(); const int tm = 8 * (bx_ & 7) + ((bx_ >> 3) & 7), km = bx_ >> 6;
             const bf16* Kl = KVB + (size_t)L * (2 * 256 * 1024); const bf16* VTl = Kl + 256 * 1024;
             if (gm) {
                 const float* ws_w = args.in[12] + (size_t)jj * 8 * 128 * 128; const float* bs = args.in[13] + (size_t)jj * 8 * 128; const float* lng = args.in[10] + (size_t)jj * BRW; const float* lnb = args.in[11] + (size_t)jj * BRW;
                 for (int i = 0; i < 4; ++i) { const int un = 4 * km + i, nb = 2 * tm + (un >> 3), gg = un & 7;
                     spatial_unit(A2, A1, VST, ws_w + (size_t)gg * 128 * 128, bs + gg * 128, lng, lnb, YB, nb, gg, lds, tid); }
             } else {
-                const float* cw = args.in[8] + (size_t)jj * 3 * BRW;
-                for (int task = wave; task < (64 / CONV_ROWS) * 6; task += NWAVES) { const int rc = task / 6, cs = task - 6 * rc; conv_rows(A1, A2, cw, YB, 256 * tm + 64 * km + CONV_ROWS * rc, cs, lane); }
+                const float* cw = args.in[8] + (size_t)jj * 3 * BRW; const int gr = 4 * tm + km;
+                if (gr > 0) { const float* cht = (const float*)(ws + WS_CHT) + ((size_t)jj * 256 + (gr - 1)) * 2 * BRW; const float* gzh = (const float*)(ws + WS_GZH) + ((size_t)jj * 256 + gr) * 2 * BRW;
+                    for (int c = 4 * tid; c < BRW; c += 4 * NWAVES * 64) {
+                        const f32x4 w0 = *(const f32x4*)(cw + c), w1 = *(const f32x4*)(cw + BRW + c), a0 = *(const f32x4*)(cht + c), a1 = *(const f32x4*)(cht + BRW + c), g0 = *(const f32x4*)(gzh + c), g1 = *(const f32x4*)(gzh + BRW + c);
+                        bf16* y0 = YB + (size_t)(64 * gr) * DM + c; bf16* y1 = y0 + DM; const v2u u0 = *(const v2u*)y0, u1 = *(const v2u*)y1;
+                        const f32x4 f0 = g0 * (w0 * a0 + w1 * a1), f1 = g1 * (w0 * a1);
+                        v2u o0, o1; o0.x = pk2(bflo(u0.x) + f0[0], bfhi(u0.x) + f0[1]); o0.y = pk2(bflo(u0.y) + f0[2], bfhi(u0.y) + f0[3]); o1.x = pk2(bflo(u1.x) + f1[0], bfhi(u1.x) + f1[1]); o1.y = pk2(bflo(u1.y) + f1[2], bfhi(u1.y) + f1[3]);
+                        *(v2u*)y0 = o0; *(v2u*)y1 = o1; } }
             }
-            attn_wg(QB, SZ, Kl, VTl, YB, tm, km, lds, tid);
+            for (int ra2 = 0; ra2 < REP_ATT; ++ra2) attn_wg(QB, SZ, Kl, VTl, YB, tm, km, lds, tid);
         }
-        { OPAQUE_IDS(); const int tm = 8 * (bx_ & 7) + ((bx_ >> 3) & 7); team_barrier(ctl, tm, 4 * L + 2, -1); }
+        { OPAQUE_IDS(); const int tm = 8 * (bx_ & 7) + ((bx_ >> 3) & 7); team_barrier(ctl, tm, 15 * ra + 4 * L + 2, -1); }
         if (IN(k0 + 2)) for (int rep = 0; rep < REP_P3; ++rep) {
             pg8::Gemm g{YB, (const bf16*)(ws + WS_WOUT) + (size_t)L * DM * DM, SEQ, DM, DM}; pg8::StaticOrder S; S.init(SEQ, DM, G, (int)blockIdx.x);
             pg8::EpiOut E{YO, YSS};
@@ -702,10 +779,12 @@
             pg8::gemm_phase<pg8::EpiOut, pg8::StaticOrder, GP_ALIGN, GP_SP2>(lds, g, S, E);
             if (REP_SYNC && rep + 1 < REP_P3) xcd_barrier(bar);
         }
-        { OPAQUE_IDS(); const int tm = 8 * (bx_ & 7) + ((bx_ >> 3) & 7); team_barrier(ctl, tm, 4 * L + 3, -1); }
+        { OPAQUE_IDS(); const int tm = 8 * (bx_ & 7) + ((bx_ >> 3) & 7); team_barrier(ctl, tm, 15 * ra + 4 * L + 3, -1); }
         if (IN(k0 + 3)) { OPAQUE_IDS(); const int tm = 8 * (bx_ & 7) + ((bx_ >> 3) & 7), km = bx_ >> 6;
-            p4_rows(YO, YSS, args.in[3] + (size_t)L * DM, HN, (float*)(ws + WS_RSTD), args.out, L == DEPTH - 1, 256 * tm + 64 * km + 8 * wave, 8, lane); }
-        if (L < DEPTH - 1) { OPAQUE_IDS(); const int tm = 8 * (bx_ & 7) + ((bx_ >> 3) & 7); team_barrier(ctl, tm, 4 * L + 4, -1); if (GRID_PER_LAYER) xcd_barrier(bar); }
+            for (int rep = 1; rep < REP_P4; ++rep) p4_rows(YO, YSS, args.in[3] + (size_t)L * DM, HN, (float*)(ws + WS_RSTD), YB, (float*)(ws + WS_RSTDM), args.out, L == DEPTH - 1, 256 * tm + 64 * km + 8 * wave, 8, lane);
+            p4_rows(YO, YSS, args.in[3] + (size_t)L * DM, HN, (float*)(ws + WS_RSTD), HN, (float*)(ws + WS_RSTD), args.out, L == DEPTH - 1, 256 * tm + 64 * km + 8 * wave, 8, lane); }
+        if (L < DEPTH - 1) { OPAQUE_IDS(); const int tm = 8 * (bx_ & 7) + ((bx_ >> 3) & 7); team_barrier(ctl, tm, 15 * ra + 4 * L + 4, -1); if (GRID_PER_LAYER) xcd_barrier(bar); }
+    }
     }
 #undef IN
 #undef SEAM
```

After: 8.369 ms. About the same (-1.3%).
